# Kernel optimization log

Measured on AMD Instinct MI355X. Metric: run time of the kernel, lower is better.

The kernel has to match this reference:

```python
"""Two layers of a bidirectional hybrid encoder trunk, applied with the same weights to two request groups.

Inputs:
  x_prompt (BATCH, SEQ, D_MODEL), x_sample (DEC_BATCH, DEC_SEQ, D_MODEL): residual streams
  c_prompt (BATCH, D_MODEL), c_sample (DEC_BATCH, D_MODEL): per-sequence conditioning vectors
Outputs:
  (y_prompt (BATCH, SEQ, D_MODEL), y_sample (DEC_BATCH, DEC_SEQ, D_MODEL))

Layer pattern: even layers = [2-D neighbourhood attention | multi-scale pooling] as parallel head groups,
odd layers = [windowed GQA with sink | short gated conv] as parallel head groups; each followed by a SwiGLU FFN.
All sub-layers: RMSNorm pre-norm, adaLN shift/scale/gate from c, plain residual add. Final RMSNorm.
"""
import jax, jax.numpy as jnp
from jax import lax

D_MODEL = 1024
BATCH = 4
SEQ = 4096
DEPTH = 2
DEC_BATCH = 2
DEC_SEQ = 16384

HEAD_DIM = 64
MIX_WIDTH = D_MODEL
NA_HEADS = (MIX_WIDTH // 2) // HEAD_DIM
NA_WIDTH = NA_HEADS * HEAD_DIM
GRID_W = 64
NA_WIN_ROWS = 8
NA_WIN_COLS = 16
POOL_WIDTH = MIX_WIDTH - NA_WIDTH
POOL_WINDOWS = (2, 4, 8, 16)
POOL_GROUPS = len(POOL_WINDOWS)
POOL_GROUP_DIM = POOL_WIDTH // POOL_GROUPS
EVEN_IN = 3 * NA_WIDTH + POOL_WIDTH
SWA_HEADS = 8
SWA_KV_HEADS = 2
SWA_WIDTH = SWA_HEADS * HEAD_DIM
SWA_KV_WIDTH = SWA_KV_HEADS * HEAD_DIM
SWA_WINDOW = 128
SWA_BLOCK = 128
CONV_WIDTH = MIX_WIDTH - SWA_WIDTH
CONV_K = 3
ODD_IN = SWA_WIDTH + 2 * SWA_KV_WIDTH + 3 * CONV_WIDTH
D_FF = -(-(8 * D_MODEL) // (3 * 256)) * 256
ROPE_THETA = 10000.0
EPS = 1e-6
N_EVEN = (DEPTH + 1) // 2
N_ODD = DEPTH // 2


def _rmsnorm(x, g):
    xf = x.astype(jnp.float32)
    y = xf * lax.rsqrt(jnp.mean(xf * xf, axis=-1, keepdims=True) + EPS)
    return (y * g.astype(jnp.float32)).astype(x.dtype)


def _modulate(h, shift, scale):
    return h * (1 + scale[:, None, :]) + shift[:, None, :]


def _rope(x):
    L = x.shape[1]
    inv = 1.0 / (ROPE_THETA ** (jnp.arange(0, HEAD_DIM, 2, dtype=jnp.float32) / HEAD_DIM))
    ang = jnp.arange(L, dtype=jnp.float32)[:, None] * inv[None, :]
    cos = jnp.cos(ang)[None, :, None, :]
    sin = jnp.sin(ang)[None, :, None, :]
    x1, x2 = jnp.split(x.astype(jnp.float32), 2, axis=-1)
    out = jnp.concatenate([x1 * cos - x2 * sin, x1 * sin + x2 * cos], axis=-1)
    return out.astype(x.dtype)


def _neighbourhood_attention(q, k, v, rpb):
    B, L, H, Dh = q.shape
    rows = L // GRID_W
    wr = min(NA_WIN_ROWS, rows)
    r = jnp.arange(rows)
    row_start = jnp.clip(r - wr // 2, 0, rows - wr)
    key_rows = row_start[:, None] + jnp.arange(wr)[None, :]
    cq = jnp.arange(GRID_W)
    col_start = jnp.clip(cq - NA_WIN_COLS // 2, 0, GRID_W - NA_WIN_COLS)
    kc = jnp.arange(GRID_W)
    col_ok = (kc[None, :] >= col_start[:, None]) & (kc[None, :] < col_start[:, None] + NA_WIN_COLS)
    qg = q.reshape(B, rows, GRID_W, H, Dh)
    kg = k.reshape(B, rows, GRID_W, H, Dh)[:, key_rows]
    vg = v.reshape(B, rows, GRID_W, H, Dh)[:, key_rows]
    s = jnp.einsum('brqhd,brikhd->bhrqik', qg, kg).astype(jnp.float32) * (Dh ** -0.5)
    dr = key_rows - r[:, None] + (NA_WIN_ROWS - 1)
    dc = jnp.clip(kc[None, :] - cq[:, None], -(NA_WIN_COLS - 1), NA_WIN_COLS - 1) + (NA_WIN_COLS - 1)
    bias = rpb.astype(jnp.float32)[:, dr][..., dc]
    bias = bias.transpose(0, 1, 3, 2, 4)
    s = jnp.where(col_ok[None, None, None, :, None, :], s + bias[None], -jnp.inf)
    p = jax.nn.softmax(s.reshape(B, H, rows, GRID_W, wr * GRID_W), axis=-1)
    p = p.reshape(B, H, rows, GRID_W, wr, GRID_W).astype(v.dtype)
    out = jnp.einsum('bhrqik,brikhd->brqhd', p, vg)
    return out.reshape(B, L, H * Dh)


def _multiscale_pool(u, w_grp, scale):
    B, L, _ = u.shape
    ug = u.reshape(B, L, POOL_GROUPS, POOL_GROUP_DIM)
    cs = jnp.cumsum(ug.astype(jnp.float32), axis=1)
    cs = jnp.pad(cs, ((0, 0), (1, 0), (0, 0), (0, 0)))
    t = jnp.arange(L)
    pooled = []
    for g, w in enumerate(POOL_WINDOWS):
        lo = jnp.clip(t - w // 2, 0, L)
        hi = jnp.clip(t - w // 2 + w, 0, L)
        csg = cs[:, :, g]
        cnt = (hi - lo).astype(jnp.float32)[None, :, None]
        pooled.append((csg[:, hi] - csg[:, lo]) / cnt)
    mixed = jnp.stack(pooled, axis=2) - ug.astype(jnp.float32)
    y = jnp.einsum('blgc,gce->blge', mixed.astype(u.dtype), w_grp)
    return y.reshape(B, L, POOL_WIDTH) * scale


def _window_gqa_sink(q, k, v, sink):
    B, L, Hq, Dh = q.shape
    Hkv = k.shape[2]
    G = Hq // Hkv
    nb = L // SWA_BLOCK
    qb = q.reshape(B, nb, SWA_BLOCK, Hkv, G, Dh)
    pad = ((0, 0), (SWA_BLOCK, SWA_BLOCK), (0, 0), (0, 0))
    kp = jnp.pad(k, pad)
    vp = jnp.pad(v, pad)
    idx = jnp.arange(nb)[:, None] * SWA_BLOCK + jnp.arange(3 * SWA_BLOCK)[None, :]
    kb = kp[:, idx]
    vb = vp[:, idx]
    s = jnp.einsum('bnqhgd,bnkhd->bhgnqk', qb, kb).astype(jnp.float32) * (Dh ** -0.5)
    qpos = jnp.arange(nb)[:, None] * SWA_BLOCK + jnp.arange(SWA_BLOCK)[None, :]
    kpos = idx - SWA_BLOCK
    ok = (jnp.abs(qpos[:, :, None] - kpos[:, None, :]) <= SWA_WINDOW) & (kpos >= 0)[:, None, :] & (kpos < L)[:, None, :]
    s = jnp.where(ok[None, None, None], s, -jnp.inf)
    sink_l = sink.astype(jnp.float32).reshape(Hkv, G)[None, :, :, None, None, None]
    m = jnp.maximum(jnp.max(s, axis=-1, keepdims=True), sink_l)
    e = jnp.exp(s - m)
    p = e / (jnp.sum(e, axis=-1, keepdims=True) + jnp.exp(sink_l - m))
    out = jnp.einsum('bhgnqk,bnkhd->bnqhgd', p.astype(v.dtype), vb)
    return out.reshape(B, L, Hq * Dh)


def _gated_short_conv(bg, cg, xin, w, b):
    u = cg * xin
    L = u.shape[1]
    up = jnp.pad(u, ((0, 0), (CONV_K // 2, CONV_K // 2), (0, 0)))
    conv = b
    for j in range(CONV_K):
        conv = conv + up[:, j:j + L] * w[j]
    return bg * conv


def _even_mixer(h, w_in, rpb, pool_w, pool_scale, w_out):
    B, L, _ = h.shape
    z = h @ w_in
    q, k, v, u = jnp.split(z, [NA_WIDTH, 2 * NA_WIDTH, 3 * NA_WIDTH], axis=-1)
    shp = (B, L, NA_HEADS, HEAD_DIM)
    a = _neighbourhood_attention(q.reshape(shp), k.reshape(shp), v.reshape(shp), rpb)
    p = _multiscale_pool(u, pool_w, pool_scale)
    return jnp.concatenate([a, p], axis=-1) @ w_out


def _odd_mixer(h, w_in, sink, conv_w, conv_b, w_out):
    B, L, _ = h.shape
    z = h @ w_in
    s1 = SWA_WIDTH
    s2 = s1 + SWA_KV_WIDTH
    s3 = s2 + SWA_KV_WIDTH
    s4 = s3 + CONV_WIDTH
    s5 = s4 + CONV_WIDTH
    q, k, v, bg, cg, xin = jnp.split(z, [s1, s2, s3, s4, s5], axis=-1)
    q = _rope(q.reshape(B, L, SWA_HEADS, HEAD_DIM))
    k = _rope(k.reshape(B, L, SWA_KV_HEADS, HEAD_DIM))
    v = v.reshape(B, L, SWA_KV_HEADS, HEAD_DIM)
    a = _window_gqa_sink(q, k, v, sink)
    d = _gated_short_conv(bg, cg, xin, conv_w, conv_b)
    return jnp.concatenate([a, d], axis=-1) @ w_out


def _swiglu(h, w1, w3, w2):
    return (jax.nn.silu(h @ w1) * (h @ w3)) @ w2


def _trunk(x, c, ada_w, ada_b, norm_g, final_g, ffn_w1, ffn_w3, ffn_w2,
           even_w_in, na_rpb, pool_w, pool_scale, even_w_out,
           odd_w_in, swa_sink, conv_w, conv_b, odd_w_out):
    c_act = jax.nn.silu(c)
    for i in range(DEPTH):
        mod = c_act @ ada_w[i] + ada_b[i]
        sh1, sc1, g1, sh2, sc2, g2 = jnp.split(mod, 6, axis=-1)
        h = _modulate(_rmsnorm(x, norm_g[i, 0]), sh1, sc1)
        j = i // 2
        if i % 2 == 0:
            mix = _even_mixer(h, even_w_in[j], na_rpb[j], pool_w[j], pool_scale[j], even_w_out[j])
        else:
            mix = _odd_mixer(h, odd_w_in[j], swa_sink[j], conv_w[j], conv_b[j], odd_w_out[j])
        x = x + g1[:, None, :] * mix
        h = _modulate(_rmsnorm(x, norm_g[i, 1]), sh2, sc2)
        x = x + g2[:, None, :] * _swiglu(h, ffn_w1[i], ffn_w3[i], ffn_w2[i])
    return _rmsnorm(x, final_g)


def setup_inputs(seed: int = 0) -> dict:
    key = jax.random.key(seed)
    ks = jax.random.split(key, 24)
    f32 = jnp.float32
    n = lambda k, s: jax.random.normal(k, s, dtype=f32)
    D = D_MODEL
    return {
        "x_prompt": n(ks[0], (BATCH, SEQ, D)),
        "x_sample": n(ks[1], (DEC_BATCH, DEC_SEQ, D)),
        "c_prompt": n(ks[2], (BATCH, D)),
        "c_sample": n(ks[3], (DEC_BATCH, D)),
        "ada_w": n(ks[4], (DEPTH, D, 6 * D)) * (0.5 * D ** -0.5),
        "ada_b": n(ks[5], (DEPTH, 6 * D)) * 0.01,
        "norm_g": 1.0 + 0.01 * n(ks[6], (DEPTH, 2, D)),
        "final_g": 1.0 + 0.01 * n(ks[7], (D,)),
        "ffn_w1": n(ks[8], (DEPTH, D, D_FF)) * D ** -0.5,
        "ffn_w3": n(ks[9], (DEPTH, D, D_FF)) * D ** -0.5,
        "ffn_w2": n(ks[10], (DEPTH, D_FF, D)) * D_FF ** -0.5,
        "even_w_in": n(ks[11], (N_EVEN, D, EVEN_IN)) * D ** -0.5,
        "na_rpb": n(ks[12], (N_EVEN, NA_HEADS, 2 * NA_WIN_ROWS - 1, 2 * NA_WIN_COLS - 1)) * 0.1,
        "pool_w": n(ks[13], (N_EVEN, POOL_GROUPS, POOL_GROUP_DIM, POOL_GROUP_DIM)) * POOL_GROUP_DIM ** -0.5,
        "pool_scale": 1.0 + 0.02 * n(ks[14], (N_EVEN, POOL_WIDTH)),
        "even_w_out": n(ks[15], (N_EVEN, MIX_WIDTH, D)) * MIX_WIDTH ** -0.5,
        "odd_w_in": n(ks[16], (N_ODD, D, ODD_IN)) * D ** -0.5,
        "swa_sink": n(ks[17], (N_ODD, SWA_HEADS)) * 0.5,
        "conv_w": n(ks[18], (N_ODD, CONV_K, CONV_WIDTH)) * CONV_K ** -0.5,
        "conv_b": n(ks[19], (N_ODD, CONV_WIDTH)) * 0.01,
        "odd_w_out": n(ks[20], (N_ODD, MIX_WIDTH, D)) * MIX_WIDTH ** -0.5,
    }


def reference(x_prompt, x_sample, c_prompt, c_sample, ada_w, ada_b, norm_g, final_g,
              ffn_w1, ffn_w3, ffn_w2, even_w_in, na_rpb, pool_w, pool_scale, even_w_out,
              odd_w_in, swa_sink, conv_w, conv_b, odd_w_out):
    y_prompt = _trunk(x_prompt, c_prompt, ada_w, ada_b, norm_g, final_g, ffn_w1, ffn_w3, ffn_w2,
                      even_w_in, na_rpb, pool_w, pool_scale, even_w_out,
                      odd_w_in, swa_sink, conv_w, conv_b, odd_w_out)
    y_sample = _trunk(x_sample, c_sample, ada_w, ada_b, norm_g, final_g, ffn_w1, ffn_w3, ffn_w2,
                      even_w_in, na_rpb, pool_w, pool_scale, even_w_out,
                      odd_w_in, swa_sink, conv_w, conv_b, odd_w_out)
    return (y_prompt, y_sample)
```

## Files before the change

### kernel.hip

```cpp
#include <hip/hip_runtime.h>
#include <hip/hip_cooperative_groups.h>
#include <cstdio>
#include <cstdint>
namespace cg = cooperative_groups;
namespace pg8 {
#define PG8_LAS __attribute__((address_space(3)))
typedef unsigned short bf16_t;
typedef short bf16x8 __attribute__((ext_vector_type(8)));
typedef float f32x4 __attribute__((ext_vector_type(4)));
typedef unsigned u32x4 __attribute__((ext_vector_type(4)));
constexpr int BM = 256, BK = 64, HALF = 128, HTB = HALF * BK * 2  , STAGE_BYTES = 8 * HTB, NXCD = 8, WGM = 8;

__host__ __device__ __forceinline__ int lds_byte(int r, int c) { const int st = (r >> 4) * 2 + (c >> 5), rr = r & 15, cc = c & 31, ob = rr * 64 + cc * 2; return st * 1024 + (ob ^ (((ob >> 9) & 1) << 5)); }
__host__ __device__ __forceinline__ void stage_rc(int b, int& R, int& C) { const int st = b / 1024, sb = b % 1024, swz = sb ^ (((sb >> 9) & 1) << 5); R = (st >> 1) * 16 + swz / 64; C = (st & 1) * 32 + (swz % 64) / 2; }
__host__ __device__ __forceinline__ int perm32(int rho) { const int n = rho >> 4, i = rho & 15; return 8 * (i >> 2) + 4 * n + (i & 3); }

struct Unit { int pm, pn; };
struct Gemm { const bf16_t* A; const bf16_t* Bt; int M, N, K; };

struct StaticOrder {
    int nM, nN, nwg, G, c;
    __host__ __device__ void init(int M, int N, int G_, int c_) { nM = M / BM; nN = N / BM; nwg = nM * nN; G = G_; c = c_; }
    __host__ __device__ bool next(int i, Unit& u) const {
        const long L = (long)i * G + c; if (L >= nwg) return false;
        int wgid = (int)L; { const int q = nwg / NXCD, r = nwg % NXCD, xcd = wgid % NXCD, off = wgid / NXCD; wgid = (xcd < r ? xcd * (q + 1) : r * (q + 1) + (xcd - r) * q) + off; }
        const int nig = WGM * nN, gid = wgid / nig, fm = gid * WGM, gsz = (nM - fm) < WGM ? (nM - fm) : WGM;
        u.pm = fm + ((wgid % nig) % gsz); u.pn = (wgid % nig) / gsz; return true;
    }
    __device__ __forceinline__ void a_ready(const Unit&) const {}
    __device__ __forceinline__ void done(const Unit&) const {}
};

typedef float f32x2_t __attribute__((ext_vector_type(2))); typedef __bf16 bf16x2_t __attribute__((ext_vector_type(2)));
__device__ __forceinline__ unsigned cvt_pk_bf16(float lo, float hi) { f32x2_t v = {lo, hi}; bf16x2_t b = __builtin_convertvector(v, bf16x2_t); return __builtin_bit_cast(unsigned, b); }

struct EpiBf16R {
    static constexpr bool PERM = true, AFTER_DRAIN = false;
    bf16_t* O; int ldc; int rope_cols; const float* cosT; const float* sinT;
    __device__ __forceinline__ void operator()(const f32x4 (&acc)[2][2][4][2], const Unit& u, int wr, int wc, int fr, int fq) const {
        const int row0 = u.pm * BM + wr * 64 + fr; const int col0 = u.pn * BM + wc * 32 + 8 * fq;
#pragma unroll
        for (int ai = 0; ai < 2; ++ai)
#pragma unroll
            for (int m = 0; m < 4; ++m) { const int row = row0 + ai * HALF + m * 16; bf16_t* rowp = O + (size_t)row * ldc + col0; const int pos = row & 16383 & (row < 16384 ? 4095 : 16383);
#pragma unroll
                for (int bj = 0; bj < 2; ++bj) { f32x4 v0 = acc[ai][bj][m][0], v1 = acc[ai][bj][m][1];
                    const int c = col0 + bj * HALF;
                    if (c < rope_cols) { const int i0 = (c & 63) >> 1; const f32x4 cs = *(const f32x4*)(cosT + (size_t)pos * 32 + i0), sn = *(const f32x4*)(sinT + (size_t)pos * 32 + i0);
                        f32x4 w0, w1;
                        w0[0] = v0[0] * cs[0] - v0[1] * sn[0]; w0[1] = v0[0] * sn[0] + v0[1] * cs[0];
                        w0[2] = v0[2] * cs[1] - v0[3] * sn[1]; w0[3] = v0[2] * sn[1] + v0[3] * cs[1];
                        w1[0] = v1[0] * cs[2] - v1[1] * sn[2]; w1[1] = v1[0] * sn[2] + v1[1] * cs[2];
                        w1[2] = v1[2] * cs[3] - v1[3] * sn[3]; w1[3] = v1[2] * sn[3] + v1[3] * cs[3];
                        v0 = w0; v1 = w1; }
                    u32x4 w; w.x = cvt_pk_bf16(v0[0], v0[1]); w.y = cvt_pk_bf16(v0[2], v0[3]); w.z = cvt_pk_bf16(v1[0], v1[1]); w.w = cvt_pk_bf16(v1[2], v1[3]);
                    *(u32x4*)(rowp + bj * HALF) = w; } }
    }
};
__device__ __forceinline__ float silu_f(float x) { return x * __builtin_amdgcn_rcpf(1.0f + __builtin_amdgcn_exp2f(-1.4426950408889634f * x)); }
struct EpiSwiGLU {
    static constexpr bool PERM = true, AFTER_DRAIN = false;
    bf16_t* O; int ldc;
    __device__ __forceinline__ void operator()(const f32x4 (&acc)[2][2][4][2], const Unit& u, int wr, int wc, int fr, int fq) const {
        const int row0 = u.pm * BM + wr * 64 + fr; const int col0 = u.pn * HALF + wc * 32 + 8 * fq;
#pragma unroll
        for (int ai = 0; ai < 2; ++ai)
#pragma unroll
            for (int m = 0; m < 4; ++m) { bf16_t* rowp = O + (size_t)(row0 + ai * HALF + m * 16) * ldc + col0;
                const f32x4 g0 = acc[ai][0][m][0], g1 = acc[ai][0][m][1], u0 = acc[ai][1][m][0], u1 = acc[ai][1][m][1];
                u32x4 w; w.x = cvt_pk_bf16(silu_f(g0[0]) * u0[0], silu_f(g0[1]) * u0[1]); w.y = cvt_pk_bf16(silu_f(g0[2]) * u0[2], silu_f(g0[3]) * u0[3]);
                w.z = cvt_pk_bf16(silu_f(g1[0]) * u1[0], silu_f(g1[1]) * u1[1]); w.w = cvt_pk_bf16(silu_f(g1[2]) * u1[2], silu_f(g1[3]) * u1[3]);
                *(u32x4*)rowp = w; }
    }
};
struct EpiRes {
    static constexpr bool PERM = false, AFTER_DRAIN = false;
    const float* srcA; const float* srcB; float* out; const float* gate;
    __device__ __forceinline__ void operator()(const f32x4 (&acc)[2][2][4][2], const Unit& u, int wr, int wc, int fr, int fq) const {
        const int rbase = u.pm * BM; const int row0 = rbase + wr * 64 + fr, col0 = u.pn * BM + wc * 32 + 4 * fq;
        const int b = rbase < 16384 ? (rbase >> 12) : 4 + ((rbase - 16384) >> 14);
        const float* src = rbase < 16384 ? srcA : srcB - (size_t)16384 * 1024;
        const float* g = gate + (size_t)b * 6144 + col0;
        f32x4 gv[2][2];
#pragma unroll
        for (int bj = 0; bj < 2; ++bj)
#pragma unroll
            for (int n = 0; n < 2; ++n) gv[bj][n] = *(const f32x4*)(g + bj * HALF + n * 16);
#pragma unroll
        for (int ai = 0; ai < 2; ++ai)
#pragma unroll
            for (int m = 0; m < 4; ++m) { const size_t off = (size_t)(row0 + ai * HALF + m * 16) * 1024 + col0;
#pragma unroll
                for (int bj = 0; bj < 2; ++bj)
#pragma unroll
                    for (int n = 0; n < 2; ++n) { const f32x4 s = *(const f32x4*)(src + off + bj * HALF + n * 16); *(f32x4*)(out + off + bj * HALF + n * 16) = s + gv[bj][n] * acc[ai][bj][m][n]; } }
    }
};

template <class Epi, class Sched, bool ALIGN_EPI = false, bool SP2 = false>
__device__ __forceinline__ void gemm_phase(PG8_LAS unsigned char* lds, const Gemm g, const Sched& S, const Epi& E) {
    int tid_ = threadIdx.x; asm volatile("" : "+v"(tid_));
    const int tid = tid_, wid = __builtin_amdgcn_readfirstlane(tid >> 6), lane = tid & 63, wr = wid >> 2, wc = wid & 3, fr = lane & 15, fq = lane >> 4;
    const int K = g.K, nt = K / BK;
    unsigned voffA[2], voffB[2];
#pragma unroll
    for (int i = 0; i < 2; ++i) { int R, C; stage_rc(tid * 16 + i * 8192, R, C); const int Rb = Epi::PERM ? ((R & ~31) + perm32(R & 31)) : R;
        voffA[i] = (unsigned)(R * K + C) * 2u; voffB[i] = (unsigned)(Rb * K + C) * 2u; }
    const size_t kstep = (size_t)(BK * 2);
    const size_t hstep = (size_t)HALF * K * 2;
    const size_t tstep = 2 * hstep;
    const unsigned ldsw = (unsigned)wid * 1024u;
    const int aoff = lds_byte(wr * 64 + fr, fq * 8), boff = lds_byte(wc * 32 + fr, fq * 8);
#define PG8_SA(b, h) (((b) * 2 + (h)) * HTB)
#define PG8_SB(b, h) ((4 + (b) * 2 + (h)) * HTB)
#define PG8_STAGE(bufoff, gbase, voff) do { _Pragma("unroll") for (int _i = 0; _i < 2; ++_i) \
        __builtin_amdgcn_global_load_lds((const unsigned*)((const char*)(gbase) + (voff)[_i]), (PG8_LAS unsigned*)(lds + (bufoff) + ldsw + _i * 8192), 16, 0, 0); } while (0)
#define PG8_LDA(dst, b, h) do { _Pragma("unroll") for (int m = 0; m < 4; ++m) _Pragma("unroll") for (int k = 0; k < 2; ++k) dst[m][k] = *(const PG8_LAS bf16x8*)(lds + PG8_SA(b, h) + aoff + m * 2048 + k * 1024); } while (0)
#define PG8_LDB(dst, b, h) do { _Pragma("unroll") for (int n = 0; n < 2; ++n) _Pragma("unroll") for (int k = 0; k < 2; ++k) dst[n][k] = *(const PG8_LAS bf16x8*)(lds + PG8_SB(b, h) + boff + n * 2048 + k * 1024); } while (0)
#define PG8_MMA(ai, bj, At, Bt) do { __builtin_amdgcn_s_setprio(1); _Pragma("unroll") for (int m = 0; m < 4; ++m) _Pragma("unroll") for (int n = 0; n < 2; ++n) _Pragma("unroll") for (int k = 0; k < 2; ++k) \
        acc[ai][bj][m][n] = __builtin_amdgcn_mfma_f32_16x16x32_bf16(Bt[n][k], At[m][k], acc[ai][bj][m][n], 0, 0, 0); __builtin_amdgcn_s_setprio(0); } while (0)
#define PG8_WAIT_V(n) asm volatile("s_waitcnt vmcnt(" #n ")" ::: "memory")
#define PG8_WAIT_L(n) asm volatile("s_waitcnt lgkmcnt(" #n ")" ::: "memory")
#define PG8_BAR __builtin_amdgcn_s_barrier()
#define PG8_SCHED __builtin_amdgcn_sched_barrier(0)
    Unit cur, nxt; int ui = 0;
    if (!S.next(0, cur)) return;
    f32x4 acc[2][2][4][2];
#pragma unroll
    for (int a = 0; a < 2; ++a)
#pragma unroll
        for (int b = 0; b < 2; ++b)
#pragma unroll
            for (int m = 0; m < 4; ++m)
#pragma unroll
                for (int n = 0; n < 2; ++n) acc[a][b][m][n] = (f32x4){0.f, 0.f, 0.f, 0.f};
    bf16x8 At[4][2], B0[2][2], B1[2][2];
    const char* cA = (const char*)g.A + (size_t)cur.pm * tstep; const char* cB = (const char*)g.Bt + (size_t)cur.pn * tstep;
    S.a_ready(cur);
    if constexpr (SP2) {
        PG8_STAGE(PG8_SB(0, 0), cB, voffB); PG8_STAGE(PG8_SB(0, 1), cB + hstep, voffB); PG8_STAGE(PG8_SA(0, 0), cA, voffA); PG8_STAGE(PG8_SA(0, 1), cA + hstep, voffA);
        if (wr == 1) PG8_BAR;
        PG8_WAIT_V(2); PG8_BAR;
        PG8_STAGE(PG8_SB(1, 0), cB + kstep, voffB); PG8_STAGE(PG8_SA(1, 0), cA + kstep, voffA); PG8_STAGE(PG8_SB(1, 1), cB + hstep + kstep, voffB);
        PG8_WAIT_V(6); PG8_BAR;
    } else {
        PG8_STAGE(PG8_SB(0, 0), cB, voffB); PG8_STAGE(PG8_SA(0, 0), cA, voffA); PG8_STAGE(PG8_SB(0, 1), cB + hstep, voffB); PG8_STAGE(PG8_SA(0, 1), cA + hstep, voffA);
        if (wr == 1) PG8_BAR;
        PG8_WAIT_V(4); PG8_BAR;
        PG8_STAGE(PG8_SB(1, 0), cB + kstep, voffB); PG8_STAGE(PG8_SA(1, 0), cA + kstep, voffA); PG8_STAGE(PG8_SB(1, 1), cB + hstep + kstep, voffB);
        PG8_WAIT_V(6); PG8_BAR;
    }
    for (;;) {
        const bool has_next = S.next(ui + 1, nxt);
        const char* nA = has_next ? (const char*)g.A + (size_t)nxt.pm * tstep : cA; const char* nB = has_next ? (const char*)g.Bt + (size_t)nxt.pn * tstep : cB;
        for (int t = 0; t < nt; t += 2) {
            const bool last = (t == nt - 2);
            const char* a1 = cA + (size_t)(t + 1) * kstep;
            const char* a2 = last ? nA : cA + (size_t)(t + 2) * kstep; const char* b2 = last ? nB : cB + (size_t)(t + 2) * kstep;
            const char* a3 = a2 + kstep; const char* b3 = b2 + kstep;
            if (last && has_next) S.a_ready(nxt);
            if constexpr (SP2) {
            PG8_LDB(B0, 0, 0); PG8_LDB(B1, 0, 1); PG8_SCHED; PG8_LDA(At, 0, 0); PG8_STAGE(PG8_SA(1, 1), a1 + hstep, voffA);
            PG8_WAIT_V(8); PG8_WAIT_L(0); PG8_BAR; PG8_MMA(0, 0, At, B0); PG8_MMA(0, 1, At, B1); PG8_BAR; PG8_SCHED;
            PG8_LDA(At, 0, 1); PG8_STAGE(PG8_SB(0, 0), b2, voffB); PG8_STAGE(PG8_SB(0, 1), b2 + hstep, voffB); PG8_STAGE(PG8_SA(0, 0), a2, voffA);
            PG8_WAIT_V(8); PG8_WAIT_L(0); PG8_BAR; PG8_MMA(1, 0, At, B0); PG8_MMA(1, 1, At, B1); PG8_BAR; PG8_SCHED;
            PG8_LDB(B0, 1, 0); PG8_LDB(B1, 1, 1); PG8_SCHED; PG8_LDA(At, 1, 0); PG8_STAGE(PG8_SA(0, 1), a2 + hstep, voffA);
            PG8_WAIT_V(8); PG8_WAIT_L(0); PG8_BAR; PG8_MMA(0, 0, At, B0); PG8_MMA(0, 1, At, B1); PG8_BAR; PG8_SCHED;
            PG8_LDA(At, 1, 1); PG8_STAGE(PG8_SB(1, 0), b3, voffB); PG8_STAGE(PG8_SB(1, 1), b3 + hstep, voffB); PG8_STAGE(PG8_SA(1, 0), a3, voffA);
            PG8_WAIT_V(8); PG8_WAIT_L(0); PG8_BAR; PG8_MMA(1, 0, At, B0); PG8_MMA(1, 1, At, B1); PG8_BAR; PG8_SCHED;
            } else {
            PG8_LDB(B0, 0, 0); PG8_SCHED; PG8_LDA(At, 0, 0); PG8_STAGE(PG8_SA(1, 1), a1 + hstep, voffA);
            PG8_WAIT_L(8); PG8_BAR; PG8_WAIT_L(0); PG8_MMA(0, 0, At, B0); PG8_BAR; PG8_SCHED;
            PG8_LDB(B1, 0, 1); PG8_STAGE(PG8_SB(0, 0), b2, voffB);
            PG8_BAR; PG8_WAIT_L(0); PG8_MMA(0, 1, At, B1); PG8_BAR;
            PG8_LDA(At, 0, 1); PG8_STAGE(PG8_SA(0, 0), a2, voffA);
            PG8_BAR; PG8_WAIT_L(0); PG8_MMA(1, 0, At, B0); PG8_BAR; PG8_SCHED;
            PG8_STAGE(PG8_SB(0, 1), b2 + hstep, voffB);
            PG8_WAIT_V(6); PG8_BAR; PG8_MMA(1, 1, At, B1); PG8_BAR;
            PG8_LDB(B0, 1, 0); PG8_SCHED; PG8_LDA(At, 1, 0); PG8_STAGE(PG8_SA(0, 1), a2 + hstep, voffA);
            PG8_WAIT_L(8); PG8_BAR; PG8_WAIT_L(0); PG8_MMA(0, 0, At, B0); PG8_BAR; PG8_SCHED;
            PG8_LDB(B1, 1, 1); PG8_STAGE(PG8_SB(1, 0), b3, voffB);
            PG8_BAR; PG8_WAIT_L(0); PG8_MMA(0, 1, At, B1); PG8_BAR;
            PG8_LDA(At, 1, 1); PG8_STAGE(PG8_SA(1, 0), a3, voffA);
            PG8_BAR; PG8_WAIT_L(0); PG8_MMA(1, 0, At, B0); PG8_BAR; PG8_SCHED;
            PG8_STAGE(PG8_SB(1, 1), b3 + hstep, voffB);
            PG8_WAIT_V(6); PG8_BAR; PG8_MMA(1, 1, At, B1); PG8_BAR;
            }
        }
        if constexpr (ALIGN_EPI) { if (wr == 0) PG8_BAR; }
        if constexpr (!Epi::AFTER_DRAIN) { E(acc, cur, wr, wc, fr, fq); S.done(cur); }
        if (!has_next) break;
#pragma unroll
        for (int a = 0; a < 2; ++a)
#pragma unroll
            for (int b = 0; b < 2; ++b)
#pragma unroll
                for (int m = 0; m < 4; ++m)
#pragma unroll
                    for (int n = 0; n < 2; ++n) acc[a][b][m][n] = (f32x4){0.f, 0.f, 0.f, 0.f};
        cur = nxt; cA = nA; cB = nB; ++ui;
        if constexpr (ALIGN_EPI) { if (wr == 1) PG8_BAR; }
    }
    PG8_WAIT_V(0);
    if constexpr (!ALIGN_EPI) { if (wr == 0) PG8_BAR; }
    PG8_BAR;
    if constexpr (Epi::AFTER_DRAIN) { E.fused(acc, cur, wr, wc, fr, fq, lds, wid, lane); S.done(cur); }
#undef PG8_SA
#undef PG8_SB
#undef PG8_STAGE
#undef PG8_LDA
#undef PG8_LDB
#undef PG8_MMA
#undef PG8_WAIT_V
#undef PG8_WAIT_L
#undef PG8_BAR
#undef PG8_SCHED
}
}

constexpr int D = 1024, TP = 16384, TS = 32768, T = TP + TS, LP = 4096, LS = 16384, NB = 6, DFF = 2816;
constexpr int EVEN_IN = 2048, ODD_IN = 2304;
constexpr float EPS = 1e-6f, LOG2E = 1.4426950408889634f;
constexpr int NWAVES = 8;
constexpr size_t MiB = 1u << 20;
constexpr size_t WS_MOD = 0;
constexpr size_t WS_CTL = 512 * 1024;
constexpr size_t WS_COS = 1 * MiB, WS_SIN = 3 * MiB;
constexpr size_t WS_WINE = 6 * MiB;
constexpr size_t WS_WOE = 10 * MiB;
constexpr size_t WS_WINO = 12 * MiB;
constexpr size_t WS_WOO = 17 * MiB;
constexpr size_t WS_W13 = 19 * MiB;
constexpr size_t WS_W2 = 41 * MiB;
constexpr size_t WS_PW = 52 * MiB;
constexpr size_t WS_HA = 54 * MiB;
constexpr size_t WS_ZR = 150 * MiB;
constexpr size_t WS_END = 414 * MiB;
constexpr int LDS_BYTES = 147456;

#define LAS __attribute__((address_space(3)))
typedef unsigned short bf16;
typedef unsigned v4u __attribute__((ext_vector_type(4)));
typedef unsigned v2u __attribute__((ext_vector_type(2)));
typedef float f32x4 __attribute__((ext_vector_type(4)));
typedef float f32x16 __attribute__((ext_vector_type(16)));
typedef short bf16x8 __attribute__((ext_vector_type(8)));
typedef short s16x4 __attribute__((ext_vector_type(4)));
#define LDS_WAIT() asm volatile("s_waitcnt lgkmcnt(0)" ::: "memory")
__device__ __forceinline__ unsigned f2bf(float f) { unsigned u = __builtin_bit_cast(unsigned, f); return (u + 0x7fffu + ((u >> 16) & 1u)) >> 16; }
__device__ __forceinline__ unsigned pk2(float lo, float hi) { return f2bf(lo) | (f2bf(hi) << 16); }
__device__ __forceinline__ float bflo(unsigned w) { return __builtin_bit_cast(float, w << 16); }
__device__ __forceinline__ float bfhi(unsigned w) { return __builtin_bit_cast(float, w & 0xffff0000u); }
__device__ __forceinline__ float wave_sum(float v) {
#pragma unroll
    for (int o = 1; o < 64; o <<= 1) v += __shfl_xor(v, o);
    return v;
}
__device__ __forceinline__ int crow(int r, int hi) { return (r & 3) + 8 * (r >> 2) + 4 * hi; }

struct Args {
    const float *x_p, *x_s, *c_p, *c_s, *ada_w, *ada_b, *norm_g, *final_g, *w1, *w3, *w2, *even_w_in, *rpb, *pool_w, *pool_scale, *even_w_out,
                *odd_w_in, *sink, *conv_w, *conv_b, *odd_w_out;
    float* out; unsigned char* ws;
};

template <class RowMap>
__device__ __forceinline__ void p0_transpose_item(const float* W, int K, int N, bf16* WT, LAS float* scr, int item, int lane, RowMap rowmap) {
    const int nblk = N / 32, kb = item / nblk, nb = item % nblk, k0 = 64 * kb, n0 = 32 * nb;
#pragma unroll 8
    for (int i = 0; i < 32; ++i) { const int kk = 2 * i + (lane >> 5); scr[kk * 33 + (lane & 31)] = W[(size_t)(k0 + kk) * N + n0 + (lane & 31)]; }
    LDS_WAIT(); asm volatile("" ::: "memory");
    const int c = lane & 7;
#pragma unroll
    for (int j = 0; j < 4; ++j) { const int n = (lane >> 3) + 8 * j; const LAS float* s = scr + (8 * c) * 33 + n;
        v4u o; o.x = pk2(s[0 * 33], s[1 * 33]); o.y = pk2(s[2 * 33], s[3 * 33]); o.z = pk2(s[4 * 33], s[5 * 33]); o.w = pk2(s[6 * 33], s[7 * 33]);
        *(v4u*)(WT + (size_t)rowmap(n0 + n) * K + k0 + 8 * c) = o; }
    LDS_WAIT(); asm volatile("" ::: "memory");
}
struct MapId { __device__ __forceinline__ int operator()(int n) const { return n; } };
struct MapRope { __device__ __forceinline__ int operator()(int n) const { if (n >= 640) return n; const int d = n & 63; return (n & ~63) + ((d & 31) << 1) + (d >> 5); } };
struct MapW1 { __device__ __forceinline__ int operator()(int n) const { return ((n >> 7) << 8) + (n & 127); } };
struct MapW3 { __device__ __forceinline__ int operator()(int n) const { return ((n >> 7) << 8) + 128 + (n & 127); } };

__device__ __forceinline__ int batch_of(int row) { return row < TP ? (row >> 12) : 4 + ((row - TP) >> 14); }

__device__ __forceinline__ void norm_row(const float* xrow, const float* gam, const float* sh, const float* sc, bf16* orow, int lane) {
    const f32x4* xr = (const f32x4*)xrow + lane;
    f32x4 v[4]; float s = 0.f;
#pragma unroll
    for (int j = 0; j < 4; ++j) { v[j] = xr[64 * j]; s += (v[j].x * v[j].x + v[j].y * v[j].y) + (v[j].z * v[j].z + v[j].w * v[j].w); }
    const float rstd = 1.f / sqrtf(wave_sum(s) * (1.f / D) + EPS);
    unsigned long long* o8 = (unsigned long long*)orow + lane;
#pragma unroll
    for (int j = 0; j < 4; ++j) { const f32x4 g = ((const f32x4*)gam)[lane + 64 * j], a = ((const f32x4*)sc)[lane + 64 * j], b = ((const f32x4*)sh)[lane + 64 * j];
        const f32x4 y = (v[j] * rstd) * g * (a + 1.0f) + b;
        o8[64 * j] = (unsigned long long)pk2(y.x, y.y) | ((unsigned long long)pk2(y.z, y.w) << 32); }
}
__device__ __forceinline__ void norm_phase(const Args& A, const float* srcA, const float* srcB, int layer, int which, int gw, int NGW, int lane) {
    const float* mod = (const float*)(A.ws + WS_MOD) + (size_t)layer * NB * 6144 + which * 3072;
    const float* gam = A.norm_g + (layer * 2 + which) * D;
    bf16* H = (bf16*)(A.ws + WS_HA);
    for (int m = gw; m < T; m += NGW) {
        const int b = batch_of(m); const float* xrow = m < TP ? srcA + (size_t)m * D : srcB + (size_t)(m - TP) * D;
        norm_row(xrow, gam, mod + (size_t)b * 6144, mod + (size_t)b * 6144 + 1024, H + (size_t)m * D, lane);
    }
}

#define MFMA32(a, b, c) __builtin_amdgcn_mfma_f32_32x32x16_bf16((a), (b), (c), 0, 0, 0)
template <class SF>
__device__ __forceinline__ void flash_tile(const bf16* Kp, const bf16* Vp, int ldz, LAS unsigned char* vt, const bf16x8 (&qf)[4], float& m, float& l, f32x16 (&o)[2], int lane, const SF& sf) {
    const int r32 = lane & 31, hi = lane >> 5;
    bf16x8 kf[4];
#pragma unroll
    for (int ds = 0; ds < 4; ++ds) kf[ds] = *(const bf16x8*)(Kp + (size_t)r32 * ldz + 16 * ds + 8 * hi);
    v4u vld[4];
#pragma unroll
    for (int i = 0; i < 4; ++i) vld[i] = *(const v4u*)(Vp + (size_t)((lane >> 3) + 8 * i) * ldz + (lane & 7) * 8);
    f32x16 p = {};
#pragma unroll
    for (int ds = 0; ds < 4; ++ds) p = MFMA32(kf[ds], qf[ds], p);
#pragma unroll
    for (int i = 0; i < 4; ++i) *(LAS v4u*)(vt + ((lane >> 3) + 8 * i) * 128 + (lane & 7) * 16) = vld[i];
    float mx = -INFINITY;
#pragma unroll
    for (int r = 0; r < 16; ++r) { p[r] = sf(p[r], r); mx = fmaxf(mx, p[r]); }
    mx = fmaxf(mx, __shfl_xor(mx, 32));
    const float mnew = fmaxf(m, mx), alpha = __builtin_amdgcn_exp2f(m - mnew);
    float rs = 0.f;
#pragma unroll
    for (int r = 0; r < 16; ++r) { p[r] = __builtin_amdgcn_exp2f(p[r] - mnew); rs += p[r]; }
    l = l * alpha + rs; m = mnew;
#pragma unroll
    for (int r = 0; r < 16; ++r) { o[0][r] *= alpha; o[1][r] *= alpha; }
    bf16x8 pb[2];
#pragma unroll
    for (int s = 0; s < 2; ++s) { v4u w; w.x = pk2(p[8 * s], p[8 * s + 1]); w.y = pk2(p[8 * s + 2], p[8 * s + 3]); w.z = pk2(p[8 * s + 4], p[8 * s + 5]); w.w = pk2(p[8 * s + 6], p[8 * s + 7]); pb[s] = __builtin_bit_cast(bf16x8, w); }
    LDS_WAIT();
    const int i16 = lane & 15, q4 = i16 >> 2, p4 = i16 & 3, blk = (lane >> 4) & 1;
#pragma unroll
    for (int dh = 0; dh < 2; ++dh)
#pragma unroll
        for (int s = 0; s < 2; ++s) {
            const LAS unsigned char* a0 = vt + (16 * s + 4 * hi + q4) * 128 + (32 * dh + 16 * blk) * 2 + 8 * p4;
            const s16x4 lo = __builtin_bit_cast(s16x4, __builtin_amdgcn_ds_read_tr16_b64_v4i16((LAS s16x4*)a0));
            const s16x4 hh = __builtin_bit_cast(s16x4, __builtin_amdgcn_ds_read_tr16_b64_v4i16((LAS s16x4*)(a0 + 8 * 128)));
            const bf16x8 vf = __builtin_shufflevector(lo, hh, 0, 1, 2, 3, 4, 5, 6, 7);
            o[dh] = MFMA32(vf, pb[s], o[dh]);
        }
    LDS_WAIT();
}
__device__ __forceinline__ void flash_store(bf16* orow, const f32x16 (&o)[2], float l, int lane) {
    const int hi = lane >> 5; const float inv = 1.0f / (l + __shfl_xor(l, 32));
#pragma unroll
    for (int dh = 0; dh < 2; ++dh)
#pragma unroll
        for (int g = 0; g < 4; ++g) { v2u w; w.x = pk2(o[dh][4 * g] * inv, o[dh][4 * g + 1] * inv); w.y = pk2(o[dh][4 * g + 2] * inv, o[dh][4 * g + 3] * inv);
            *(v2u*)(orow + 32 * dh + 8 * g + 4 * hi) = w; }
}

__device__ __forceinline__ void p0_phase(const Args& A, LAS unsigned char* lds, int tid, int lane, int wave, int G) {
    float* mod = (float*)(A.ws + WS_MOD);
    {
        LAS float* cact = (LAS float*)lds;
        LAS float* part = (LAS float*)(lds + 24576);
        for (int i = tid; i < NB * D; i += NWAVES * 64) { const int b = i >> 10, k = i & 1023; const float c = b < 4 ? A.c_p[b * D + k] : A.c_s[(b - 4) * D + k]; cact[i] = c / (1.0f + __expf(-c)); }
        __syncthreads();
        for (int cb = blockIdx.x; cb < 2 * 6144 / 64; cb += G) {
            const int layer = cb / 96, j = (cb % 96) * 64 + lane; const float* w = A.ada_w + (size_t)layer * D * 6144 + j;
            float acc[NB] = {0.f, 0.f, 0.f, 0.f, 0.f, 0.f};
            const int k0 = wave * 128;
#pragma unroll 16
            for (int k = 0; k < 128; ++k) { const float wv = w[(size_t)(k0 + k) * 6144];
#pragma unroll
                for (int b = 0; b < NB; ++b) acc[b] += cact[b * D + k0 + k] * wv; }
#pragma unroll
            for (int b = 0; b < NB; ++b) part[(wave * NB + b) * 64 + lane] = acc[b];
            __syncthreads();
            if (wave < NB) { float s = A.ada_b[layer * 6144 + j];
#pragma unroll
                for (int w8 = 0; w8 < NWAVES; ++w8) s += part[(w8 * NB + wave) * 64 + lane];
                mod[((size_t)layer * NB + wave) * 6144 + j] = s; }
            __syncthreads();
        }
    }
    const int gw = blockIdx.x * NWAVES + wave, NGW = G * NWAVES;
    {
        float* cosT = (float*)(A.ws + WS_COS); float* sinT = (float*)(A.ws + WS_SIN);
        for (int i = blockIdx.x * NWAVES * 64 + tid; i < 16384 * 32; i += G * NWAVES * 64) {
            const int pos = i >> 5, k = i & 31; const float inv = 1.0f / powf(10000.0f, (float)(2 * k) / 64.0f); const float ang = (float)pos * inv;
            double s, c; sincos((double)ang, &s, &c); cosT[i] = (float)c; sinT[i] = (float)s; }
    }
    {
        LAS float* scr = (LAS float*)(lds + 65536 + wave * 8704);
        constexpr int I_WINE = 16 * 64, I_WO = 16 * 32, I_WINO = 16 * 72, I_W1 = 16 * 88, I_W2 = 44 * 32, I_PW = 2 * 4;
        constexpr int NITEMS = I_WINE + 2 * I_WO + I_WINO + 4 * I_W1 + 2 * I_W2 + 4 * I_PW;
        bf16* ws16 = (bf16*)A.ws;
        for (int it = gw; it < NITEMS; it += NGW) {
            int r = it;
            if (r < I_WINE) { p0_transpose_item(A.even_w_in, D, EVEN_IN, (bf16*)(A.ws + WS_WINE), scr, r, lane, MapId()); continue; } r -= I_WINE;
            if (r < I_WO) { p0_transpose_item(A.even_w_out, D, D, (bf16*)(A.ws + WS_WOE), scr, r, lane, MapId()); continue; } r -= I_WO;
            if (r < I_WO) { p0_transpose_item(A.odd_w_out, D, D, (bf16*)(A.ws + WS_WOO), scr, r, lane, MapId()); continue; } r -= I_WO;
            if (r < I_WINO) { p0_transpose_item(A.odd_w_in, D, ODD_IN, (bf16*)(A.ws + WS_WINO), scr, r, lane, MapRope()); continue; } r -= I_WINO;
            if (r < 2 * I_W1) { const int l = r / I_W1; p0_transpose_item(A.w1 + (size_t)l * D * DFF, D, DFF, (bf16*)(A.ws + WS_W13) + (size_t)l * 5632 * D, scr, r % I_W1, lane, MapW1()); continue; } r -= 2 * I_W1;
            if (r < 2 * I_W1) { const int l = r / I_W1; p0_transpose_item(A.w3 + (size_t)l * D * DFF, D, DFF, (bf16*)(A.ws + WS_W13) + (size_t)l * 5632 * D, scr, r % I_W1, lane, MapW3()); continue; } r -= 2 * I_W1;
            if (r < 2 * I_W2) { const int l = r / I_W2; p0_transpose_item(A.w2 + (size_t)l * DFF * D, DFF, D, (bf16*)(A.ws + WS_W2) + (size_t)l * D * DFF, scr, r % I_W2, lane, MapId()); continue; } r -= 2 * I_W2;
            { const int g = r / I_PW; p0_transpose_item(A.pool_w + (size_t)g * 128 * 128, 128, 128, (bf16*)(A.ws + WS_PW) + (size_t)g * 128 * 128, scr, r % I_PW, lane, MapId()); }
        }
        (void)ws16;
    }
}

struct SfNA { const LAS float* rp; int cq, cs, kc0, hi;
    __device__ __forceinline__ float operator()(float p, int r) const { const int kc = kc0 + crow(r, hi); const bool ok = (kc >= cs) && (kc < cs + 16); int dc = kc - cq + 15; dc = dc < 0 ? 0 : (dc > 30 ? 30 : dc);
        return ok ? (p * 0.125f + rp[dc]) * LOG2E : -INFINITY; } };
__device__ __forceinline__ void even_mixer_phase(const Args& A, LAS unsigned char* lds, int tid, int lane, int wave, int G) {
    const bf16* Z = (const bf16*)(A.ws + WS_ZR); bf16* AO = (bf16*)(A.ws + WS_HA);
    LAS float* rpb = (LAS float*)lds;
    for (int i = tid; i < 8 * 15 * 31; i += NWAVES * 64) rpb[i] = A.rpb[i];
    __syncthreads();
    LAS unsigned char* vt = lds + 16384 + wave * 4096;
    const int gw = blockIdx.x * NWAVES + wave, NGW = G * NWAVES; const int r32 = lane & 31, hi = lane >> 5;
    constexpr int NTT = T / 32;
#pragma unroll 1
    for (int it = gw; it < NTT * 8; it += NGW) {
        const int hh = it / NTT, tt = it % NTT, t0 = tt * 32;
        const int L = t0 < TP ? LP : LS, rows = L / 64, pos0 = t0 & (L - 1), sb = t0 - pos0;
        const int r = pos0 >> 6, cq = (pos0 & 63) + r32; int cs = cq - 8; cs = cs < 0 ? 0 : (cs > 48 ? 48 : cs);
        int rs = r - 4; rs = rs < 0 ? 0 : (rs > rows - 8 ? rows - 8 : rs);
        bf16x8 qf[4];
#pragma unroll
        for (int ds = 0; ds < 4; ++ds) qf[ds] = *(const bf16x8*)(Z + (size_t)(t0 + r32) * EVEN_IN + hh * 64 + 16 * ds + 8 * hi);
        float m = -1e30f, l = 0.f; f32x16 o[2]; o[0] = f32x16{}; o[1] = f32x16{};
#pragma unroll 1
        for (int i = 0; i < 8; ++i) { const int kr = rs + i, dr = kr - r + 7;
#pragma unroll 1
            for (int ct = 0; ct < 2; ++ct) { const size_t tk0 = (size_t)sb + kr * 64 + ct * 32;
                SfNA sf{rpb + (hh * 15 + dr) * 31, cq, cs, ct * 32, hi};
                flash_tile(Z + tk0 * EVEN_IN + 512 + hh * 64, Z + tk0 * EVEN_IN + 1024 + hh * 64, EVEN_IN, vt, qf, m, l, o, lane, sf); } }
        flash_store(AO + (size_t)(t0 + r32) * D + hh * 64, o, l, lane);
    }
    const bf16* PW = (const bf16*)(A.ws + WS_PW);
#pragma unroll 1
    for (int it = gw; it < NTT * 4; it += NGW) {
        const int g = it / NTT, tt = it % NTT, t0 = tt * 32, w = 2 << g, half = w >> 1;
        const int L = t0 < TP ? LP : LS, pos0 = t0 & (L - 1), sb = t0 - pos0, pos = pos0 + r32;
        const int lo = pos - half < 0 ? 0 : pos - half, hiw = pos + half > L ? L : pos + half; const float rc = 1.0f / (float)(hiw - lo);
        const bf16* ub = Z + 1536 + g * 128 + 8 * hi;
        bf16x8 bfr[8];
#pragma unroll
        for (int ks = 0; ks < 8; ++ks) {
            float sm[8] = {0.f, 0.f, 0.f, 0.f, 0.f, 0.f, 0.f, 0.f};
            for (int j = 0; j < w; ++j) { const int tp = pos - half + j; if (tp >= 0 && tp < L) { const v4u v = *(const v4u*)(ub + (size_t)(sb + tp) * EVEN_IN + 16 * ks);
                sm[0] += bflo(v.x); sm[1] += bfhi(v.x); sm[2] += bflo(v.y); sm[3] += bfhi(v.y); sm[4] += bflo(v.z); sm[5] += bfhi(v.z); sm[6] += bflo(v.w); sm[7] += bfhi(v.w); } }
            const v4u u = *(const v4u*)(ub + (size_t)(sb + pos) * EVEN_IN + 16 * ks);
            v4u mx; mx.x = pk2(sm[0] * rc - bflo(u.x), sm[1] * rc - bfhi(u.x)); mx.y = pk2(sm[2] * rc - bflo(u.y), sm[3] * rc - bfhi(u.y));
            mx.z = pk2(sm[4] * rc - bflo(u.z), sm[5] * rc - bfhi(u.z)); mx.w = pk2(sm[6] * rc - bflo(u.w), sm[7] * rc - bfhi(u.w));
            bfr[ks] = __builtin_bit_cast(bf16x8, mx);
        }
#pragma unroll
        for (int et = 0; et < 4; ++et) { f32x16 acc = {};
#pragma unroll
            for (int ks = 0; ks < 8; ++ks) { const bf16x8 af = *(const bf16x8*)(PW + (size_t)g * 16384 + (size_t)(32 * et + r32) * 128 + 16 * ks + 8 * hi); acc = MFMA32(af, bfr[ks], acc); }
            bf16* orow = AO + (size_t)(t0 + r32) * D + 512 + g * 128 + 32 * et; const float* scl = A.pool_scale + g * 128 + 32 * et;
#pragma unroll
            for (int q = 0; q < 4; ++q) { const f32x4 sv = *(const f32x4*)(scl + 8 * q + 4 * hi); v2u wv; wv.x = pk2(acc[4 * q] * sv.x, acc[4 * q + 1] * sv.y); wv.y = pk2(acc[4 * q + 2] * sv.z, acc[4 * q + 3] * sv.w);
                *(v2u*)(orow + 8 * q + 4 * hi) = wv; } }
    }
}

struct SfSWA { int mode, qi, hi;
    __device__ __forceinline__ float operator()(float p, int r) const { const int ki = crow(r, hi); const bool ok = mode == 0 || (mode < 0 ? ki >= qi : ki <= qi); return ok ? p * (0.125f * LOG2E) : -INFINITY; } };
__device__ __forceinline__ void odd_mixer_phase(const Args& A, LAS unsigned char* lds, int tid, int lane, int wave, int G) {
    const bf16* Z = (const bf16*)(A.ws + WS_ZR); bf16* AO = (bf16*)(A.ws + WS_HA);
    LAS unsigned char* vt = lds + 16384 + wave * 4096;
    const int gw = blockIdx.x * NWAVES + wave, NGW = G * NWAVES; const int r32 = lane & 31, hi = lane >> 5;
    constexpr int NTT = T / 32;
#pragma unroll 1
    for (int it = gw; it < NTT * 8; it += NGW) {
        const int hq = it / NTT, tt = it % NTT, t0 = tt * 32, kvh = hq >> 2;
        const int L = t0 < TP ? LP : LS, pos0 = t0 & (L - 1), sb = t0 - pos0;
        bf16x8 qf[4];
#pragma unroll
        for (int ds = 0; ds < 4; ++ds) qf[ds] = *(const bf16x8*)(Z + (size_t)(t0 + r32) * ODD_IN + hq * 64 + 16 * ds + 8 * hi);
        float m = A.sink[hq] * LOG2E, l = hi == 0 ? 1.0f : 0.0f; f32x16 o[2]; o[0] = f32x16{}; o[1] = f32x16{};
#pragma unroll 1
        for (int jt = -4; jt <= 4; ++jt) { const int kp0 = pos0 + 32 * jt; if (kp0 < 0 || kp0 >= L) continue;
            const size_t tk0 = (size_t)sb + kp0; SfSWA sf{jt == -4 ? -1 : (jt == 4 ? 1 : 0), r32, hi};
            flash_tile(Z + tk0 * ODD_IN + 512 + kvh * 64, Z + tk0 * ODD_IN + 640 + kvh * 64, ODD_IN, vt, qf, m, l, o, lane, sf); }
        flash_store(AO + (size_t)(t0 + r32) * D + hq * 64, o, l, lane);
    }
    for (size_t i = (size_t)blockIdx.x * NWAVES * 64 + tid; i < (size_t)T * 64; i += (size_t)G * NWAVES * 64) {
        const int t = (int)(i >> 6), c = (int)(i & 63) * 8; const int L = t < TP ? LP : LS, pos = t & (L - 1);
        const bf16* zr = Z + (size_t)t * ODD_IN; const v4u bg = *(const v4u*)(zr + 768 + c);
        float cv[8]; { const f32x4 b0 = *(const f32x4*)(A.conv_b + c), b1 = *(const f32x4*)(A.conv_b + c + 4); cv[0] = b0.x; cv[1] = b0.y; cv[2] = b0.z; cv[3] = b0.w; cv[4] = b1.x; cv[5] = b1.y; cv[6] = b1.z; cv[7] = b1.w; }
#pragma unroll
        for (int j = 0; j < 3; ++j) { const int tp = pos + j - 1; if (tp < 0 || tp >= L) continue;
            const bf16* zp = zr + (ptrdiff_t)(j - 1) * ODD_IN; const v4u cgv = *(const v4u*)(zp + 1280 + c), xv = *(const v4u*)(zp + 1792 + c);
            const f32x4 w0 = *(const f32x4*)(A.conv_w + j * 512 + c), w1 = *(const f32x4*)(A.conv_w + j * 512 + c + 4);
            cv[0] += w0.x * (bflo(cgv.x) * bflo(xv.x)); cv[1] += w0.y * (bfhi(cgv.x) * bfhi(xv.x)); cv[2] += w0.z * (bflo(cgv.y) * bflo(xv.y)); cv[3] += w0.w * (bfhi(cgv.y) * bfhi(xv.y));
            cv[4] += w1.x * (bflo(cgv.z) * bflo(xv.z)); cv[5] += w1.y * (bfhi(cgv.z) * bfhi(xv.z)); cv[6] += w1.z * (bflo(cgv.w) * bflo(xv.w)); cv[7] += w1.w * (bfhi(cgv.w) * bfhi(xv.w)); }
        v4u o; o.x = pk2(bflo(bg.x) * cv[0], bfhi(bg.x) * cv[1]); o.y = pk2(bflo(bg.y) * cv[2], bfhi(bg.y) * cv[3]); o.z = pk2(bflo(bg.z) * cv[4], bfhi(bg.z) * cv[5]); o.w = pk2(bflo(bg.w) * cv[6], bfhi(bg.w) * cv[7]);
        *(v4u*)(AO + (size_t)t * D + 512 + c) = o;
    }
}

#define XB_TMO      128
#define XB_XCNT(j)  (256  + 64 * (j))
#define XB_XSUB(j)  (1280 + 64 * (j))
#define XB_XGEN(j)  (2304 + 64 * (j))
#define XB_TOP      3328
#define XB_TOPGEN   3392
#define XCD_BAR_WORDS 3456
#define XB_SPIN_CAP (1u << 18)

__device__ __forceinline__ unsigned xb_ld(unsigned* p)              { return __hip_atomic_load(p, __ATOMIC_RELAXED, __HIP_MEMORY_SCOPE_AGENT); }
__device__ __forceinline__ unsigned xb_add(unsigned* p, unsigned v) { return __hip_atomic_fetch_add(p, v, __ATOMIC_RELAXED, __HIP_MEMORY_SCOPE_AGENT); }
__device__ __forceinline__ unsigned xb_xcc_id() { return (unsigned)__builtin_amdgcn_s_getreg((3 << 11) | 20) & 0xFu; }
#define XB_SPIN(cond, bar) do { unsigned _sp = 0; while (cond) { __builtin_amdgcn_s_sleep(1); \
    if ((++_sp & 255u) == 0u) { if (xb_ld(&(bar)[XB_TMO])) break; if (_sp > XB_SPIN_CAP) { atomicAdd(&(bar)[XB_TMO], 1u); break; } } } } while (0)

struct XcdBarrier {
    unsigned* bar; unsigned x;
    volatile LAS unsigned* st;
};

__device__ __forceinline__ XcdBarrier xcd_barrier_post(unsigned* bar, volatile LAS unsigned* st) {
    XcdBarrier b; b.bar = bar; b.x = xb_xcc_id(); b.st = st;
    if (threadIdx.x == 0) (void)xb_add(&bar[XB_XCNT(b.x)], 1u);
    return b;
}
__device__ __forceinline__ void xcd_barrier_complete(unsigned* bar, unsigned x, unsigned& nloc, unsigned& nx) {
    const unsigned G = gridDim.x * gridDim.y * gridDim.z;
    unsigned sum, cnt, mine, sp = 0u;
    for (;;) {
        sum = 0u; cnt = 0u; mine = 0u;
#pragma unroll
        for (unsigned j = 0; j < 16; ++j) { const unsigned c = xb_ld(&bar[XB_XCNT(j)]); sum += c; cnt += (c > 0u) ? 1u : 0u; mine = (j == x) ? c : mine; }
        if (sum == G) break;
        __builtin_amdgcn_s_sleep(1);
        if ((++sp & 255u) == 0u) { if (xb_ld(&bar[XB_TMO])) break; if (sp > XB_SPIN_CAP) { atomicAdd(&bar[XB_TMO], 1u); break; } }
    }
    nloc = mine > 0u ? mine : 1u; nx = cnt > 0u ? cnt : 1u;
}

__device__ __forceinline__ void xcd_barrier(const XcdBarrier& b) {
    asm volatile("s_waitcnt vmcnt(0)" ::: "memory");
    __syncthreads();
    if (threadIdx.x == 0) {
        unsigned* bar = b.bar;
        __builtin_amdgcn_s_waitcnt(0);
        unsigned nloc = b.st[0], nx = b.st[1];
        if (nloc == 0u) { xcd_barrier_complete(bar, b.x, nloc, nx); b.st[0] = nloc; b.st[1] = nx; }
        const unsigned old = xb_add(&bar[XB_XSUB(b.x)], 1u);
        const unsigned gen = old / nloc;
        if (old + 1u == (gen + 1u) * nloc) {
            __builtin_amdgcn_fence(__ATOMIC_RELEASE, "agent");
            asm volatile("s_waitcnt vmcnt(0)" ::: "memory");
            const unsigned og = xb_add(&bar[XB_TOP], 1u);
            const unsigned tg = og / nx;
            if (og + 1u == (tg + 1u) * nx) xb_add(&bar[XB_TOPGEN], 1u);
            else XB_SPIN(xb_ld(&bar[XB_TOPGEN]) == tg, bar);
            __builtin_amdgcn_fence(__ATOMIC_ACQUIRE, "agent");
            xb_add(&bar[XB_XGEN(b.x)], 1u);
            asm volatile("s_waitcnt vmcnt(0)" ::: "memory");
        } else {
            XB_SPIN(xb_ld(&bar[XB_XGEN(b.x)]) == gen, bar);
            __builtin_amdgcn_fence(__ATOMIC_ACQUIRE, "agent");
            asm volatile("s_waitcnt vmcnt(0)" ::: "memory");
        }
    }
    __syncthreads();
}

__global__ void __launch_bounds__(NWAVES * 64, 2) hybrid_fwd(Args A) {
    extern __shared__ __attribute__((aligned(16))) unsigned char lds_raw[];
    LAS unsigned char* lds = (LAS unsigned char*)lds_raw;
    cg::grid_group grid = cg::this_grid();
    int tid = threadIdx.x, lane = tid & 63, wave = __builtin_amdgcn_readfirstlane(tid >> 6); const int G = gridDim.x;
    int gw = blockIdx.x * NWAVES + wave; const int NGW = G * NWAVES;
    float* const X = A.out; const float* const mod = (const float*)(A.ws + WS_MOD);
    bf16* const HA = (bf16*)(A.ws + WS_HA); bf16* const ZR = (bf16*)(A.ws + WS_ZR);
    const float* cosT = (const float*)(A.ws + WS_COS); const float* sinT = (const float*)(A.ws + WS_SIN);

#define RELAUNDER() do { int t_ = threadIdx.x; asm volatile("" : "+v"(t_)); tid = t_; lane = tid & 63; wave = __builtin_amdgcn_readfirstlane(tid >> 6); gw = blockIdx.x * NWAVES + wave; } while (0)
    p0_phase(A, lds, tid, lane, wave, G);
    { unsigned* bw = (unsigned*)(A.ws + WS_CTL); if (blockIdx.x == 0) for (int i = threadIdx.x; i < XCD_BAR_WORDS; i += NWAVES * 64) __hip_atomic_store(bw + i, 0u, __ATOMIC_RELAXED, __HIP_MEMORY_SCOPE_AGENT); }
    volatile LAS unsigned* bst = (volatile LAS unsigned*)(lds + 143360);
    if (threadIdx.x < 2) bst[threadIdx.x] = 0u;
    grid.sync();
    const XcdBarrier xbar = xcd_barrier_post((unsigned*)(A.ws + WS_CTL), bst);
#pragma unroll 1
    for (int layer = 0; layer < 2; ++layer) {
        const float* srcA = layer == 0 ? A.x_p : X; const float* srcB = layer == 0 ? A.x_s : X + (size_t)TP * D;
        RELAUNDER(); norm_phase(A, srcA, srcB, layer, 0, gw, NGW, lane);
        xcd_barrier(xbar);
        {
            const int N = layer == 0 ? EVEN_IN : ODD_IN;
            pg8::Gemm g{HA, (const bf16*)(A.ws + (layer == 0 ? WS_WINE : WS_WINO)), T, N, D}; pg8::StaticOrder S; S.init(T, N, G, (int)blockIdx.x);
            pg8::EpiBf16R E{ZR, N, layer == 0 ? 0 : 640, cosT, sinT};
            pg8::gemm_phase<pg8::EpiBf16R, pg8::StaticOrder, true, true>(lds, g, S, E);
        }
        xcd_barrier(xbar);
        RELAUNDER();
        if (layer == 0) even_mixer_phase(A, lds, tid, lane, wave, G); else odd_mixer_phase(A, lds, tid, lane, wave, G);
        xcd_barrier(xbar);
        {
            pg8::Gemm g{HA, (const bf16*)(A.ws + (layer == 0 ? WS_WOE : WS_WOO)), T, D, D}; pg8::StaticOrder S; S.init(T, D, G, (int)blockIdx.x);
            pg8::EpiRes E{srcA, srcB, X, mod + (size_t)layer * NB * 6144 + 2048};
            pg8::gemm_phase<pg8::EpiRes, pg8::StaticOrder, true, true>(lds, g, S, E);
        }
        xcd_barrier(xbar);
        RELAUNDER(); norm_phase(A, X, X + (size_t)TP * D, layer, 1, gw, NGW, lane);
        xcd_barrier(xbar);
        {
            pg8::Gemm g{HA, (const bf16*)(A.ws + WS_W13) + (size_t)layer * 5632 * D, T, 5632, D}; pg8::StaticOrder S; S.init(T, 5632, G, (int)blockIdx.x);
            pg8::EpiSwiGLU E{ZR, DFF};
            pg8::gemm_phase<pg8::EpiSwiGLU, pg8::StaticOrder, true, true>(lds, g, S, E);
        }
        xcd_barrier(xbar);
        {
            pg8::Gemm g{ZR, (const bf16*)(A.ws + WS_W2) + (size_t)layer * D * DFF, T, D, DFF}; pg8::StaticOrder S; S.init(T, D, G, (int)blockIdx.x);
            pg8::EpiRes E{X, X + (size_t)TP * D, X, mod + (size_t)layer * NB * 6144 + 5120};
            pg8::gemm_phase<pg8::EpiRes, pg8::StaticOrder, true, true>(lds, g, S, E);
        }
        xcd_barrier(xbar);
    }
    RELAUNDER();
    for (int mrow = gw; mrow < T; mrow += NGW) {
        f32x4* xr = (f32x4*)(X + (size_t)mrow * D) + lane; f32x4 v[4]; float s = 0.f;
#pragma unroll
        for (int j = 0; j < 4; ++j) { v[j] = xr[64 * j]; s += (v[j].x * v[j].x + v[j].y * v[j].y) + (v[j].z * v[j].z + v[j].w * v[j].w); }
        const float rstd = 1.f / sqrtf(wave_sum(s) * (1.f / D) + EPS);
#pragma unroll
        for (int j = 0; j < 4; ++j) xr[64 * j] = (v[j] * rstd) * ((const f32x4*)A.final_g)[lane + 64 * j];
    }
}

extern "C" void kernel_launch(void* const* d_in, const int* in_sizes, int n_in, void* d_out, int out_size, void* d_ws, size_t ws_size, hipStream_t stream) {
    static int grid = 0;
    if (grid == 0) {
        if (n_in != 21 || out_size != T * D || ws_size < WS_END) { fprintf(stderr, "kernel_launch: unexpected shapes (n_in %d out %d ws %zu)\n", n_in, out_size, ws_size); grid = -1; return; }
        int dev = 0, cus = 0, per_cu = 0;
        hipGetDevice(&dev); hipDeviceGetAttribute(&cus, hipDeviceAttributeMultiprocessorCount, dev);
        hipFuncSetAttribute((const void*)hybrid_fwd, hipFuncAttributeMaxDynamicSharedMemorySize, LDS_BYTES);
        if (hipOccupancyMaxActiveBlocksPerMultiprocessor(&per_cu, (const void*)hybrid_fwd, NWAVES * 64, LDS_BYTES) != hipSuccess || per_cu < 1) per_cu = 1;
        (void)hipGetLastError();
        grid = cus * per_cu;
    }
    if (grid < 0) return;
    Args a{};
    const float** p = (const float**)&a;
    for (int i = 0; i < 21; ++i) p[i] = (const float*)d_in[i];
    a.out = (float*)d_out; a.ws = (unsigned char*)d_ws;
    void* args[] = {&a};
    hipError_t e = hipLaunchCooperativeKernel((const void*)hybrid_fwd, dim3(grid), dim3(NWAVES * 64), args, LDS_BYTES, stream);
    if (e != hipSuccess) fprintf(stderr, "cooperative launch failed: %s (grid %d)\n", hipGetErrorString(e), grid);
}
```

Baseline: 3.179 ms.

## Fold RMSNorm and adaLN into GEMM epilogues and pipeline SWA KV loads

Removes the standalone norm phases and their grid barriers. Residual GEMM epilogues now write the gamma/scale-premultiplied bf16 input for the next GEMM and atomically accumulate row sum-of-squares. The consuming GEMM epilogues apply rstd and a precomputed shift·W bias, which a new prologue phase computes per batch. Also double-buffers K/V loads in windowed attention, skips the online-softmax rescale when the max is unchanged, and restructures pooling loops. The cost is an extra workspace buffer, atomics, and bf16 rounding of unnormalised activations, which can change accuracy.

After: 2.989 ms. 6.0% less time.

```diff
diff --git a/kernel.hip b/kernel.hip
--- a/kernel.hip
+++ b/kernel.hip
@@ -34,17 +34,23 @@
 typedef float f32x2_t __attribute__((ext_vector_type(2))); typedef __bf16 bf16x2_t __attribute__((ext_vector_type(2)));
 __device__ __forceinline__ unsigned cvt_pk_bf16(float lo, float hi) { f32x2_t v = {lo, hi}; bf16x2_t b = __builtin_convertvector(v, bf16x2_t); return __builtin_bit_cast(unsigned, b); }
 
+__device__ __forceinline__ int epi_batch(int rbase) { return rbase < 16384 ? (rbase >> 12) : 4 + ((rbase - 16384) >> 14); }
 struct EpiBf16R {
     static constexpr bool PERM = true, AFTER_DRAIN = false;
-    bf16_t* O; int ldc; int rope_cols; const float* cosT; const float* sinT;
+    bf16_t* O; int ldc; int rope_cols; const float* cosT; const float* sinT; const float* ssq; const float* sw; int swld;
     __device__ __forceinline__ void operator()(const f32x4 (&acc)[2][2][4][2], const Unit& u, int wr, int wc, int fr, int fq) const {
         const int row0 = u.pm * BM + wr * 64 + fr; const int col0 = u.pn * BM + wc * 32 + 8 * fq;
+        const float* swp = sw + (size_t)epi_batch(u.pm * BM) * swld + col0;
+        f32x4 swv[2][2];
+#pragma unroll
+        for (int bj = 0; bj < 2; ++bj) { swv[bj][0] = *(const f32x4*)(swp + bj * HALF); swv[bj][1] = *(const f32x4*)(swp + bj * HALF + 4); }
 #pragma unroll
         for (int ai = 0; ai < 2; ++ai)
 #pragma unroll
-            for (int m = 0; m < 4; ++m) { const int row = row0 + ai * HALF + m * 16; bf16_t* rowp = O + (size_t)row * ldc + col0; const int pos = row & 16383 & (row < 16384 ? 4095 : 16383);
-#pragma unroll
-                for (int bj = 0; bj < 2; ++bj) { f32x4 v0 = acc[ai][bj][m][0], v1 = acc[ai][bj][m][1];
+            for (int m = 0; m < 4; ++m) { const int row = row0 + ai * HALF + m * 16; bf16_t* rowp = O + (size_t)row * ldc + col0; const int pos = row & (row < 16384 ? 4095 : 16383);
+                const float rstd = __builtin_amdgcn_rsqf(ssq[row] * (1.0f / 1024.0f) + 1e-6f);
+#pragma unroll
+                for (int bj = 0; bj < 2; ++bj) { f32x4 v0 = acc[ai][bj][m][0] * rstd + swv[bj][0], v1 = acc[ai][bj][m][1] * rstd + swv[bj][1];
                     const int c = col0 + bj * HALF;
                     if (c < rope_cols) { const int i0 = (c & 63) >> 1; const f32x4 cs = *(const f32x4*)(cosT + (size_t)pos * 32 + i0), sn = *(const f32x4*)(sinT + (size_t)pos * 32 + i0);
                         f32x4 w0, w1;
@@ -60,40 +66,47 @@
 __device__ __forceinline__ float silu_f(float x) { return x * __builtin_amdgcn_rcpf(1.0f + __builtin_amdgcn_exp2f(-1.4426950408889634f * x)); }
 struct EpiSwiGLU {
     static constexpr bool PERM = true, AFTER_DRAIN = false;
-    bf16_t* O; int ldc;
+    bf16_t* O; int ldc; const float* ssq; const float* sw;
     __device__ __forceinline__ void operator()(const f32x4 (&acc)[2][2][4][2], const Unit& u, int wr, int wc, int fr, int fq) const {
         const int row0 = u.pm * BM + wr * 64 + fr; const int col0 = u.pn * HALF + wc * 32 + 8 * fq;
+        const float* swp = sw + (size_t)epi_batch(u.pm * BM) * 5632 + u.pn * BM + wc * 32 + 8 * fq;
+        const f32x4 sg0 = *(const f32x4*)(swp), sg1 = *(const f32x4*)(swp + 4), su0 = *(const f32x4*)(swp + HALF), su1 = *(const f32x4*)(swp + HALF + 4);
 #pragma unroll
         for (int ai = 0; ai < 2; ++ai)
 #pragma unroll
-            for (int m = 0; m < 4; ++m) { bf16_t* rowp = O + (size_t)(row0 + ai * HALF + m * 16) * ldc + col0;
-                const f32x4 g0 = acc[ai][0][m][0], g1 = acc[ai][0][m][1], u0 = acc[ai][1][m][0], u1 = acc[ai][1][m][1];
+            for (int m = 0; m < 4; ++m) { const int row = row0 + ai * HALF + m * 16; bf16_t* rowp = O + (size_t)row * ldc + col0;
+                const float rstd = __builtin_amdgcn_rsqf(ssq[row] * (1.0f / 1024.0f) + 1e-6f);
+                const f32x4 g0 = acc[ai][0][m][0] * rstd + sg0, g1 = acc[ai][0][m][1] * rstd + sg1, u0 = acc[ai][1][m][0] * rstd + su0, u1 = acc[ai][1][m][1] * rstd + su1;
                 u32x4 w; w.x = cvt_pk_bf16(silu_f(g0[0]) * u0[0], silu_f(g0[1]) * u0[1]); w.y = cvt_pk_bf16(silu_f(g0[2]) * u0[2], silu_f(g0[3]) * u0[3]);
                 w.z = cvt_pk_bf16(silu_f(g1[0]) * u1[0], silu_f(g1[1]) * u1[1]); w.w = cvt_pk_bf16(silu_f(g1[2]) * u1[2], silu_f(g1[3]) * u1[3]);
                 *(u32x4*)rowp = w; }
     }
 };
-struct EpiRes {
+template <bool FUSE> struct EpiRes {
     static constexpr bool PERM = false, AFTER_DRAIN = false;
     const float* srcA; const float* srcB; float* out; const float* gate;
+    float* ssqn; const float* gpn; bf16_t* xg;
     __device__ __forceinline__ void operator()(const f32x4 (&acc)[2][2][4][2], const Unit& u, int wr, int wc, int fr, int fq) const {
         const int rbase = u.pm * BM; const int row0 = rbase + wr * 64 + fr, col0 = u.pn * BM + wc * 32 + 4 * fq;
-        const int b = rbase < 16384 ? (rbase >> 12) : 4 + ((rbase - 16384) >> 14);
+        const int b = epi_batch(rbase);
         const float* src = rbase < 16384 ? srcA : srcB - (size_t)16384 * 1024;
         const float* g = gate + (size_t)b * 6144 + col0;
-        f32x4 gv[2][2];
+        f32x4 gv[2][2], gpv[2][2];
 #pragma unroll
         for (int bj = 0; bj < 2; ++bj)
 #pragma unroll
-            for (int n = 0; n < 2; ++n) gv[bj][n] = *(const f32x4*)(g + bj * HALF + n * 16);
+            for (int n = 0; n < 2; ++n) { gv[bj][n] = *(const f32x4*)(g + bj * HALF + n * 16); if (FUSE) gpv[bj][n] = *(const f32x4*)(gpn + (size_t)b * 1024 + col0 + bj * HALF + n * 16); }
 #pragma unroll
         for (int ai = 0; ai < 2; ++ai)
 #pragma unroll
-            for (int m = 0; m < 4; ++m) { const size_t off = (size_t)(row0 + ai * HALF + m * 16) * 1024 + col0;
+            for (int m = 0; m < 4; ++m) { const int row = row0 + ai * HALF + m * 16; const size_t off = (size_t)row * 1024 + col0; float s2 = 0.f;
 #pragma unroll
                 for (int bj = 0; bj < 2; ++bj)
 #pragma unroll
-                    for (int n = 0; n < 2; ++n) { const f32x4 s = *(const f32x4*)(src + off + bj * HALF + n * 16); *(f32x4*)(out + off + bj * HALF + n * 16) = s + gv[bj][n] * acc[ai][bj][m][n]; } }
+                    for (int n = 0; n < 2; ++n) { const f32x4 s = *(const f32x4*)(src + off + bj * HALF + n * 16); const f32x4 o = s + gv[bj][n] * acc[ai][bj][m][n]; *(f32x4*)(out + off + bj * HALF + n * 16) = o;
+                        if (FUSE) { s2 += (o[0] * o[0] + o[1] * o[1]) + (o[2] * o[2] + o[3] * o[3]); const f32x4 y = o * gpv[bj][n];
+                            unsigned long long w = (unsigned long long)cvt_pk_bf16(y[0], y[1]) | ((unsigned long long)cvt_pk_bf16(y[2], y[3]) << 32); *(unsigned long long*)(xg + off + bj * HALF + n * 16) = w; } }
+                if (FUSE) { s2 += __shfl_xor(s2, 16); s2 += __shfl_xor(s2, 32); if (fq == 0) __hip_atomic_fetch_add(ssqn + row, s2, __ATOMIC_RELAXED, __HIP_MEMORY_SCOPE_AGENT); } }
     }
 };
 
@@ -235,7 +248,12 @@
 constexpr size_t WS_PW = 52 * MiB;
 constexpr size_t WS_HA = 54 * MiB;
 constexpr size_t WS_ZR = 150 * MiB;
-constexpr size_t WS_END = 414 * MiB;
+constexpr size_t WS_H2 = 414 * MiB;
+constexpr size_t WS_END = 510 * MiB;
+constexpr size_t WS_GP = 640 * 1024;
+constexpr size_t WS_SWIN = 5 * MiB;
+constexpr size_t WS_SWUP = 5 * MiB + 128 * 1024;
+constexpr size_t WS_S = 53 * MiB;
 constexpr int LDS_BYTES = 147456;
 
 #define LAS __attribute__((address_space(3)))
@@ -284,57 +302,93 @@
 
 __device__ __forceinline__ int batch_of(int row) { return row < TP ? (row >> 12) : 4 + ((row - TP) >> 14); }
 
-__device__ __forceinline__ void norm_row(const float* xrow, const float* gam, const float* sh, const float* sc, bf16* orow, int lane) {
+__device__ __forceinline__ void norm_row(const float* xrow, const float* gam, const float* sc, bf16* orow, float* sq, int lane) {
     const f32x4* xr = (const f32x4*)xrow + lane;
     f32x4 v[4]; float s = 0.f;
 #pragma unroll
     for (int j = 0; j < 4; ++j) { v[j] = xr[64 * j]; s += (v[j].x * v[j].x + v[j].y * v[j].y) + (v[j].z * v[j].z + v[j].w * v[j].w); }
-    const float rstd = 1.f / sqrtf(wave_sum(s) * (1.f / D) + EPS);
+    s = wave_sum(s); if (lane == 0) *sq = s;
     unsigned long long* o8 = (unsigned long long*)orow + lane;
 #pragma unroll
-    for (int j = 0; j < 4; ++j) { const f32x4 g = ((const f32x4*)gam)[lane + 64 * j], a = ((const f32x4*)sc)[lane + 64 * j], b = ((const f32x4*)sh)[lane + 64 * j];
-        const f32x4 y = (v[j] * rstd) * g * (a + 1.0f) + b;
+    for (int j = 0; j < 4; ++j) { const f32x4 g = ((const f32x4*)gam)[lane + 64 * j], a = ((const f32x4*)sc)[lane + 64 * j];
+        const f32x4 y = v[j] * g * (a + 1.0f);
         o8[64 * j] = (unsigned long long)pk2(y.x, y.y) | ((unsigned long long)pk2(y.z, y.w) << 32); }
 }
-__device__ __forceinline__ void norm_phase(const Args& A, const float* srcA, const float* srcB, int layer, int which, int gw, int NGW, int lane) {
-    const float* mod = (const float*)(A.ws + WS_MOD) + (size_t)layer * NB * 6144 + which * 3072;
-    const float* gam = A.norm_g + (layer * 2 + which) * D;
-    bf16* H = (bf16*)(A.ws + WS_HA);
+__device__ __forceinline__ void p1_phase(const Args& A, LAS unsigned char* lds, int tid, int lane, int wave, int G) {
+    const float* mod = (const float*)(A.ws + WS_MOD);
+    float* GP = (float*)(A.ws + WS_GP);
+    for (int i = blockIdx.x * NWAVES * 64 + tid; i < 4 * NB * D; i += G * NWAVES * 64) { const int sidx = i / (NB * D), b = (i / D) % NB, k = i & 1023; const int l = sidx >> 1, wh = sidx & 1;
+        GP[i] = A.norm_g[sidx * D + k] * (1.0f + mod[((size_t)l * NB + b) * 6144 + wh * 3072 + 1024 + k]); }
+    LAS float* shv = (LAS float*)lds;
+    LAS float* part = (LAS float*)(lds + 24576);
+    float* SWin = (float*)(A.ws + WS_SWIN); float* SWup = (float*)(A.ws + WS_SWUP);
+    for (int cb = blockIdx.x; cb < 244; cb += G) {
+        const float* W; int N, n0, l, wh, kind; int r = cb;
+        if (r < 32) { kind = 0; l = 0; wh = 0; W = A.even_w_in; N = EVEN_IN; n0 = r * 64; }
+        else if (r < 68) { r -= 32; kind = 1; l = 1; wh = 0; W = A.odd_w_in; N = ODD_IN; n0 = r * 64; }
+        else { r -= 68; const int q = r / 44; l = q >> 1; kind = 2 + (q & 1); wh = 1; W = (kind == 2 ? A.w1 : A.w3) + (size_t)l * D * DFF; N = DFF; n0 = (r % 44) * 64; }
+        __syncthreads();
+        for (int i = tid; i < NB * D; i += NWAVES * 64) { const int b = i >> 10, k = i & 1023; shv[i] = mod[((size_t)l * NB + b) * 6144 + wh * 3072 + k]; }
+        __syncthreads();
+        const int n = n0 + lane; const float* w = W + n; float acc[NB] = {0.f, 0.f, 0.f, 0.f, 0.f, 0.f}; const int k0 = wave * 128;
+#pragma unroll 16
+        for (int k = 0; k < 128; ++k) { const float wv = w[(size_t)(k0 + k) * N];
+#pragma unroll
+            for (int b = 0; b < NB; ++b) acc[b] += shv[b * D + k0 + k] * wv; }
+#pragma unroll
+        for (int b = 0; b < NB; ++b) part[(wave * NB + b) * 64 + lane] = acc[b];
+        __syncthreads();
+        if (wave < NB) { float sm = 0.f;
+#pragma unroll
+            for (int w8 = 0; w8 < NWAVES; ++w8) sm += part[(w8 * NB + wave) * 64 + lane];
+            const int nn = kind == 1 ? MapRope()(n) : (kind == 2 ? MapW1()(n) : (kind == 3 ? MapW3()(n) : n));
+            float* dst = kind < 2 ? SWin + ((size_t)l * NB + wave) * ODD_IN : SWup + ((size_t)l * NB + wave) * 5632; dst[nn] = sm; }
+    }
+    __syncthreads();
+    const int gw = blockIdx.x * NWAVES + wave, NGW = G * NWAVES;
+    bf16* H = (bf16*)(A.ws + WS_HA); float* S0 = (float*)(A.ws + WS_S);
     for (int m = gw; m < T; m += NGW) {
-        const int b = batch_of(m); const float* xrow = m < TP ? srcA + (size_t)m * D : srcB + (size_t)(m - TP) * D;
-        norm_row(xrow, gam, mod + (size_t)b * 6144, mod + (size_t)b * 6144 + 1024, H + (size_t)m * D, lane);
+        const int b = batch_of(m); const float* xrow = m < TP ? A.x_p + (size_t)m * D : A.x_s + (size_t)(m - TP) * D;
+        norm_row(xrow, A.norm_g, mod + (size_t)b * 6144 + 1024, H + (size_t)m * D, S0 + m, lane);
     }
 }
 
 #define MFMA32(a, b, c) __builtin_amdgcn_mfma_f32_32x32x16_bf16((a), (b), (c), 0, 0, 0)
+struct KVFrag { bf16x8 kf[4]; v4u vld[4]; };
+__device__ __forceinline__ void flash_load(KVFrag& f, const bf16* Kp, const bf16* Vp, int ldz, int lane) {
+    const int r32 = lane & 31, hi = lane >> 5;
+#pragma unroll
+    for (int ds = 0; ds < 4; ++ds) f.kf[ds] = *(const bf16x8*)(Kp + (size_t)r32 * ldz + 16 * ds + 8 * hi);
+#pragma unroll
+    for (int i = 0; i < 4; ++i) f.vld[i] = *(const v4u*)(Vp + (size_t)((lane >> 3) + 8 * i) * ldz + (lane & 7) * 8);
+    asm volatile("" ::: "memory");
+}
 template <class SF>
-__device__ __forceinline__ void flash_tile(const bf16* Kp, const bf16* Vp, int ldz, LAS unsigned char* vt, const bf16x8 (&qf)[4], float& m, float& l, f32x16 (&o)[2], int lane, const SF& sf) {
-    const int r32 = lane & 31, hi = lane >> 5;
-    bf16x8 kf[4];
-#pragma unroll
-    for (int ds = 0; ds < 4; ++ds) kf[ds] = *(const bf16x8*)(Kp + (size_t)r32 * ldz + 16 * ds + 8 * hi);
-    v4u vld[4];
-#pragma unroll
-    for (int i = 0; i < 4; ++i) vld[i] = *(const v4u*)(Vp + (size_t)((lane >> 3) + 8 * i) * ldz + (lane & 7) * 8);
+__device__ __forceinline__ void flash_compute(const KVFrag& f, LAS unsigned char* vt, const bf16x8 (&qf)[4], float& m, float& l, f32x16 (&o)[2], int lane, const SF& sf) {
+    const int hi = lane >> 5;
     f32x16 p = {};
 #pragma unroll
-    for (int ds = 0; ds < 4; ++ds) p = MFMA32(kf[ds], qf[ds], p);
-#pragma unroll
-    for (int i = 0; i < 4; ++i) *(LAS v4u*)(vt + ((lane >> 3) + 8 * i) * 128 + (lane & 7) * 16) = vld[i];
+    for (int ds = 0; ds < 4; ++ds) p = MFMA32(f.kf[ds], qf[ds], p);
+#pragma unroll
+    for (int i = 0; i < 4; ++i) *(LAS v4u*)(vt + ((lane >> 3) + 8 * i) * 128 + (lane & 7) * 16) = f.vld[i];
     float mx = -INFINITY;
 #pragma unroll
     for (int r = 0; r < 16; ++r) { p[r] = sf(p[r], r); mx = fmaxf(mx, p[r]); }
     mx = fmaxf(mx, __shfl_xor(mx, 32));
-    const float mnew = fmaxf(m, mx), alpha = __builtin_amdgcn_exp2f(m - mnew);
+    const float mnew = fmaxf(m, mx);
+    if (__builtin_amdgcn_ballot_w64(mnew > m) != 0ull) {
+        const float alpha = __builtin_amdgcn_exp2f(m - mnew); l *= alpha;
+#pragma unroll
+        for (int r = 0; r < 16; ++r) { o[0][r] *= alpha; o[1][r] *= alpha; }
+        m = mnew;
+    }
     float rs = 0.f;
 #pragma unroll
-    for (int r = 0; r < 16; ++r) { p[r] = __builtin_amdgcn_exp2f(p[r] - mnew); rs += p[r]; }
-    l = l * alpha + rs; m = mnew;
-#pragma unroll
-    for (int r = 0; r < 16; ++r) { o[0][r] *= alpha; o[1][r] *= alpha; }
+    for (int r = 0; r < 16; ++r) { p[r] = __builtin_amdgcn_exp2f(p[r] - m); rs += p[r]; }
+    l += rs;
     bf16x8 pb[2];
 #pragma unroll
-    for (int s = 0; s < 2; ++s) { v4u w; w.x = pk2(p[8 * s], p[8 * s + 1]); w.y = pk2(p[8 * s + 2], p[8 * s + 3]); w.z = pk2(p[8 * s + 4], p[8 * s + 5]); w.w = pk2(p[8 * s + 6], p[8 * s + 7]); pb[s] = __builtin_bit_cast(bf16x8, w); }
+    for (int s = 0; s < 2; ++s) { v4u w; w.x = pg8::cvt_pk_bf16(p[8 * s], p[8 * s + 1]); w.y = pg8::cvt_pk_bf16(p[8 * s + 2], p[8 * s + 3]); w.z = pg8::cvt_pk_bf16(p[8 * s + 4], p[8 * s + 5]); w.w = pg8::cvt_pk_bf16(p[8 * s + 6], p[8 * s + 7]); pb[s] = __builtin_bit_cast(bf16x8, w); }
     LDS_WAIT();
     const int i16 = lane & 15, q4 = i16 >> 2, p4 = i16 & 3, blk = (lane >> 4) & 1;
 #pragma unroll
@@ -384,6 +438,7 @@
         }
     }
     const int gw = blockIdx.x * NWAVES + wave, NGW = G * NWAVES;
+    { float* S = (float*)(A.ws + WS_S) + T; for (int i = blockIdx.x * NWAVES * 64 + tid; i < 3 * T; i += G * NWAVES * 64) S[i] = 0.f; }
     {
         float* cosT = (float*)(A.ws + WS_COS); float* sinT = (float*)(A.ws + WS_SIN);
         for (int i = blockIdx.x * NWAVES * 64 + tid; i < 16384 * 32; i += G * NWAVES * 64) {
@@ -410,34 +465,46 @@
     }
 }
 
-struct SfNA { const LAS float* rp; int cq, cs, kc0, hi;
-    __device__ __forceinline__ float operator()(float p, int r) const { const int kc = kc0 + crow(r, hi); const bool ok = (kc >= cs) && (kc < cs + 16); int dc = kc - cq + 15; dc = dc < 0 ? 0 : (dc > 30 ? 30 : dc);
-        return ok ? (p * 0.125f + rp[dc]) * LOG2E : -INFINITY; } };
+struct SfNA { const LAS float* rp; bool rowok; int cq, cs, kc0, hi;
+    __device__ __forceinline__ float operator()(float p, int r) const { const int kc = kc0 + crow(r, hi); const bool ok = rowok && (kc >= cs) && (kc < cs + 16); int dc = kc - cq + 15; dc = dc < 0 ? 0 : (dc > 30 ? 30 : dc);
+        return ok ? p * (0.125f * LOG2E) + rp[dc] : -INFINITY; } };
 __device__ __forceinline__ void even_mixer_phase(const Args& A, LAS unsigned char* lds, int tid, int lane, int wave, int G) {
     const bf16* Z = (const bf16*)(A.ws + WS_ZR); bf16* AO = (bf16*)(A.ws + WS_HA);
     LAS float* rpb = (LAS float*)lds;
-    for (int i = tid; i < 8 * 15 * 31; i += NWAVES * 64) rpb[i] = A.rpb[i];
+    for (int i = tid; i < 8 * 15 * 31; i += NWAVES * 64) rpb[i] = A.rpb[i] * LOG2E;
     __syncthreads();
     LAS unsigned char* vt = lds + 16384 + wave * 4096;
     const int gw = blockIdx.x * NWAVES + wave, NGW = G * NWAVES; const int r32 = lane & 31, hi = lane >> 5;
     constexpr int NTT = T / 32;
 #pragma unroll 1
     for (int it = gw; it < NTT * 8; it += NGW) {
-        const int hh = it / NTT, tt = it % NTT, t0 = tt * 32;
-        const int L = t0 < TP ? LP : LS, rows = L / 64, pos0 = t0 & (L - 1), sb = t0 - pos0;
-        const int r = pos0 >> 6, cq = (pos0 & 63) + r32; int cs = cq - 8; cs = cs < 0 ? 0 : (cs > 48 ? 48 : cs);
-        int rs = r - 4; rs = rs < 0 ? 0 : (rs > rows - 8 ? rows - 8 : rs);
+        const int hh = it / NTT, tt = it % NTT;
+        int sb, rows, rem; if (tt < 512) { sb = (tt >> 7) * LP; rows = 64; rem = tt & 127; } else { const int t2 = tt - 512; sb = TP + (t2 >> 9) * LS; rows = 256; rem = t2 & 511; }
+        const int r0 = (rem >> 2) * 2, c0 = (rem & 3) * 16;
+        const int rq = r0 + (r32 >> 4), cq = c0 + (r32 & 15); int cs = cq - 8; cs = cs < 0 ? 0 : (cs > 48 ? 48 : cs);
+        int rsq = rq - 4; rsq = rsq < 0 ? 0 : (rsq > rows - 8 ? rows - 8 : rsq);
+        int rs0 = r0 - 4; rs0 = rs0 < 0 ? 0 : (rs0 > rows - 8 ? rows - 8 : rs0); int rs1 = r0 - 3; rs1 = rs1 < 0 ? 0 : (rs1 > rows - 8 ? rows - 8 : rs1);
+        const int nkr = rs1 + 8 - rs0;
+        int kc0 = c0 - 8; kc0 = kc0 < 0 ? 0 : (kc0 > 32 ? 32 : kc0);
+        const size_t qtok = (size_t)sb + rq * 64 + cq;
         bf16x8 qf[4];
 #pragma unroll
-        for (int ds = 0; ds < 4; ++ds) qf[ds] = *(const bf16x8*)(Z + (size_t)(t0 + r32) * EVEN_IN + hh * 64 + 16 * ds + 8 * hi);
+        for (int ds = 0; ds < 4; ++ds) qf[ds] = *(const bf16x8*)(Z + qtok * EVEN_IN + hh * 64 + 16 * ds + 8 * hi);
         float m = -1e30f, l = 0.f; f32x16 o[2]; o[0] = f32x16{}; o[1] = f32x16{};
+        const bf16* kbase = Z + ((size_t)sb + rs0 * 64 + kc0) * EVEN_IN + 512 + hh * 64;
+        KVFrag fa, fb;
+        flash_load(fa, kbase, kbase + 512, EVEN_IN, lane);
 #pragma unroll 1
-        for (int i = 0; i < 8; ++i) { const int kr = rs + i, dr = kr - r + 7;
-#pragma unroll 1
-            for (int ct = 0; ct < 2; ++ct) { const size_t tk0 = (size_t)sb + kr * 64 + ct * 32;
-                SfNA sf{rpb + (hh * 15 + dr) * 31, cq, cs, ct * 32, hi};
-                flash_tile(Z + tk0 * EVEN_IN + 512 + hh * 64, Z + tk0 * EVEN_IN + 1024 + hh * 64, EVEN_IN, vt, qf, m, l, o, lane, sf); } }
-        flash_store(AO + (size_t)(t0 + r32) * D + hh * 64, o, l, lane);
+        for (int i = 0; i < nkr; i += 2) {
+            if (i + 1 < nkr) flash_load(fb, kbase + (size_t)(i + 1) * 64 * EVEN_IN, kbase + (size_t)(i + 1) * 64 * EVEN_IN + 512, EVEN_IN, lane);
+            { const int kr = rs0 + i; const bool ok = kr >= rsq && kr < rsq + 8; int dr = kr - rq + 7; dr = dr < 0 ? 0 : (dr > 14 ? 14 : dr);
+              SfNA sf{rpb + (hh * 15 + dr) * 31, ok, cq, cs, kc0, hi}; flash_compute(fa, vt, qf, m, l, o, lane, sf); }
+            if (i + 1 < nkr) {
+                if (i + 2 < nkr) flash_load(fa, kbase + (size_t)(i + 2) * 64 * EVEN_IN, kbase + (size_t)(i + 2) * 64 * EVEN_IN + 512, EVEN_IN, lane);
+                const int kr = rs0 + i + 1; const bool ok = kr >= rsq && kr < rsq + 8; int dr = kr - rq + 7; dr = dr < 0 ? 0 : (dr > 14 ? 14 : dr);
+                SfNA sf{rpb + (hh * 15 + dr) * 31, ok, cq, cs, kc0, hi}; flash_compute(fb, vt, qf, m, l, o, lane, sf); }
+        }
+        flash_store(AO + qtok * D + hh * 64, o, l, lane);
     }
     const bf16* PW = (const bf16*)(A.ws + WS_PW);
 #pragma unroll 1
@@ -446,24 +513,34 @@
         const int L = t0 < TP ? LP : LS, pos0 = t0 & (L - 1), sb = t0 - pos0, pos = pos0 + r32;
         const int lo = pos - half < 0 ? 0 : pos - half, hiw = pos + half > L ? L : pos + half; const float rc = 1.0f / (float)(hiw - lo);
         const bf16* ub = Z + 1536 + g * 128 + 8 * hi;
+        float sm[8][8];
+#pragma unroll
+        for (int ks = 0; ks < 8; ++ks)
+#pragma unroll
+            for (int e = 0; e < 8; ++e) sm[ks][e] = 0.f;
+#pragma unroll 2
+        for (int j = 0; j < w; ++j) { int tp = pos - half + j; const float wt = (tp >= 0 && tp < L) ? 1.0f : 0.0f; tp = tp < 0 ? 0 : (tp >= L ? L - 1 : tp);
+            const bf16* up = ub + (size_t)(sb + tp) * EVEN_IN;
+            v4u v[8];
+#pragma unroll
+            for (int ks = 0; ks < 8; ++ks) v[ks] = *(const v4u*)(up + 16 * ks);
+#pragma unroll
+            for (int ks = 0; ks < 8; ++ks) { sm[ks][0] += wt * bflo(v[ks].x); sm[ks][1] += wt * bfhi(v[ks].x); sm[ks][2] += wt * bflo(v[ks].y); sm[ks][3] += wt * bfhi(v[ks].y);
+                sm[ks][4] += wt * bflo(v[ks].z); sm[ks][5] += wt * bfhi(v[ks].z); sm[ks][6] += wt * bflo(v[ks].w); sm[ks][7] += wt * bfhi(v[ks].w); } }
         bf16x8 bfr[8];
-#pragma unroll
-        for (int ks = 0; ks < 8; ++ks) {
-            float sm[8] = {0.f, 0.f, 0.f, 0.f, 0.f, 0.f, 0.f, 0.f};
-            for (int j = 0; j < w; ++j) { const int tp = pos - half + j; if (tp >= 0 && tp < L) { const v4u v = *(const v4u*)(ub + (size_t)(sb + tp) * EVEN_IN + 16 * ks);
-                sm[0] += bflo(v.x); sm[1] += bfhi(v.x); sm[2] += bflo(v.y); sm[3] += bfhi(v.y); sm[4] += bflo(v.z); sm[5] += bfhi(v.z); sm[6] += bflo(v.w); sm[7] += bfhi(v.w); } }
-            const v4u u = *(const v4u*)(ub + (size_t)(sb + pos) * EVEN_IN + 16 * ks);
-            v4u mx; mx.x = pk2(sm[0] * rc - bflo(u.x), sm[1] * rc - bfhi(u.x)); mx.y = pk2(sm[2] * rc - bflo(u.y), sm[3] * rc - bfhi(u.y));
-            mx.z = pk2(sm[4] * rc - bflo(u.z), sm[5] * rc - bfhi(u.z)); mx.w = pk2(sm[6] * rc - bflo(u.w), sm[7] * rc - bfhi(u.w));
-            bfr[ks] = __builtin_bit_cast(bf16x8, mx);
-        }
+        { const bf16* up = ub + (size_t)(sb + pos) * EVEN_IN;
+#pragma unroll
+          for (int ks = 0; ks < 8; ++ks) { const v4u u = *(const v4u*)(up + 16 * ks);
+            v4u mx; mx.x = pg8::cvt_pk_bf16(sm[ks][0] * rc - bflo(u.x), sm[ks][1] * rc - bfhi(u.x)); mx.y = pg8::cvt_pk_bf16(sm[ks][2] * rc - bflo(u.y), sm[ks][3] * rc - bfhi(u.y));
+            mx.z = pg8::cvt_pk_bf16(sm[ks][4] * rc - bflo(u.z), sm[ks][5] * rc - bfhi(u.z)); mx.w = pg8::cvt_pk_bf16(sm[ks][6] * rc - bflo(u.w), sm[ks][7] * rc - bfhi(u.w));
+            bfr[ks] = __builtin_bit_cast(bf16x8, mx); } }
 #pragma unroll
         for (int et = 0; et < 4; ++et) { f32x16 acc = {};
 #pragma unroll
             for (int ks = 0; ks < 8; ++ks) { const bf16x8 af = *(const bf16x8*)(PW + (size_t)g * 16384 + (size_t)(32 * et + r32) * 128 + 16 * ks + 8 * hi); acc = MFMA32(af, bfr[ks], acc); }
             bf16* orow = AO + (size_t)(t0 + r32) * D + 512 + g * 128 + 32 * et; const float* scl = A.pool_scale + g * 128 + 32 * et;
 #pragma unroll
-            for (int q = 0; q < 4; ++q) { const f32x4 sv = *(const f32x4*)(scl + 8 * q + 4 * hi); v2u wv; wv.x = pk2(acc[4 * q] * sv.x, acc[4 * q + 1] * sv.y); wv.y = pk2(acc[4 * q + 2] * sv.z, acc[4 * q + 3] * sv.w);
+            for (int q = 0; q < 4; ++q) { const f32x4 sv = *(const f32x4*)(scl + 8 * q + 4 * hi); v2u wv; wv.x = pg8::cvt_pk_bf16(acc[4 * q] * sv.x, acc[4 * q + 1] * sv.y); wv.y = pg8::cvt_pk_bf16(acc[4 * q + 2] * sv.z, acc[4 * q + 3] * sv.w);
                 *(v2u*)(orow + 8 * q + 4 * hi) = wv; } }
     }
 }
@@ -483,10 +560,18 @@
 #pragma unroll
         for (int ds = 0; ds < 4; ++ds) qf[ds] = *(const bf16x8*)(Z + (size_t)(t0 + r32) * ODD_IN + hq * 64 + 16 * ds + 8 * hi);
         float m = A.sink[hq] * LOG2E, l = hi == 0 ? 1.0f : 0.0f; f32x16 o[2]; o[0] = f32x16{}; o[1] = f32x16{};
+        int jlo = -(pos0 >> 5); jlo = jlo < -4 ? -4 : jlo; int jhi = (L - 32 - pos0) >> 5; jhi = jhi > 4 ? 4 : jhi;
+        const bf16* kbase = Z + ((size_t)sb + pos0) * ODD_IN + 512 + kvh * 64;
+        KVFrag fa, fb;
+        flash_load(fa, kbase + (ptrdiff_t)jlo * 32 * ODD_IN, kbase + (ptrdiff_t)jlo * 32 * ODD_IN + 128, ODD_IN, lane);
 #pragma unroll 1
-        for (int jt = -4; jt <= 4; ++jt) { const int kp0 = pos0 + 32 * jt; if (kp0 < 0 || kp0 >= L) continue;
-            const size_t tk0 = (size_t)sb + kp0; SfSWA sf{jt == -4 ? -1 : (jt == 4 ? 1 : 0), r32, hi};
-            flash_tile(Z + tk0 * ODD_IN + 512 + kvh * 64, Z + tk0 * ODD_IN + 640 + kvh * 64, ODD_IN, vt, qf, m, l, o, lane, sf); }
+        for (int jt = jlo; jt <= jhi; jt += 2) {
+            if (jt + 1 <= jhi) flash_load(fb, kbase + (ptrdiff_t)(jt + 1) * 32 * ODD_IN, kbase + (ptrdiff_t)(jt + 1) * 32 * ODD_IN + 128, ODD_IN, lane);
+            { SfSWA sf{jt == -4 ? -1 : (jt == 4 ? 1 : 0), r32, hi}; flash_compute(fa, vt, qf, m, l, o, lane, sf); }
+            if (jt + 1 <= jhi) {
+                if (jt + 2 <= jhi) flash_load(fa, kbase + (ptrdiff_t)(jt + 2) * 32 * ODD_IN, kbase + (ptrdiff_t)(jt + 2) * 32 * ODD_IN + 128, ODD_IN, lane);
+                SfSWA sf{jt + 1 == 4 ? 1 : 0, r32, hi}; flash_compute(fb, vt, qf, m, l, o, lane, sf); }
+        }
         flash_store(AO + (size_t)(t0 + r32) * D + hq * 64, o, l, lane);
     }
     for (size_t i = (size_t)blockIdx.x * NWAVES * 64 + tid; i < (size_t)T * 64; i += (size_t)G * NWAVES * 64) {
@@ -589,15 +674,16 @@
     if (threadIdx.x < 2) bst[threadIdx.x] = 0u;
     grid.sync();
     const XcdBarrier xbar = xcd_barrier_post((unsigned*)(A.ws + WS_CTL), bst);
+    RELAUNDER(); p1_phase(A, lds, tid, lane, wave, G);
+    xcd_barrier(xbar);
+    float* const SS = (float*)(A.ws + WS_S); const float* const GP = (const float*)(A.ws + WS_GP); bf16* const H2 = (bf16*)(A.ws + WS_H2);
 #pragma unroll 1
     for (int layer = 0; layer < 2; ++layer) {
         const float* srcA = layer == 0 ? A.x_p : X; const float* srcB = layer == 0 ? A.x_s : X + (size_t)TP * D;
-        RELAUNDER(); norm_phase(A, srcA, srcB, layer, 0, gw, NGW, lane);
-        xcd_barrier(xbar);
         {
             const int N = layer == 0 ? EVEN_IN : ODD_IN;
             pg8::Gemm g{HA, (const bf16*)(A.ws + (layer == 0 ? WS_WINE : WS_WINO)), T, N, D}; pg8::StaticOrder S; S.init(T, N, G, (int)blockIdx.x);
-            pg8::EpiBf16R E{ZR, N, layer == 0 ? 0 : 640, cosT, sinT};
+            pg8::EpiBf16R E{ZR, N, layer == 0 ? 0 : 640, cosT, sinT, SS + (size_t)(layer * 2) * T, (const float*)(A.ws + WS_SWIN) + (size_t)layer * NB * ODD_IN, ODD_IN};
             pg8::gemm_phase<pg8::EpiBf16R, pg8::StaticOrder, true, true>(lds, g, S, E);
         }
         xcd_barrier(xbar);
@@ -606,22 +692,22 @@
         xcd_barrier(xbar);
         {
             pg8::Gemm g{HA, (const bf16*)(A.ws + (layer == 0 ? WS_WOE : WS_WOO)), T, D, D}; pg8::StaticOrder S; S.init(T, D, G, (int)blockIdx.x);
-            pg8::EpiRes E{srcA, srcB, X, mod + (size_t)layer * NB * 6144 + 2048};
-            pg8::gemm_phase<pg8::EpiRes, pg8::StaticOrder, true, true>(lds, g, S, E);
-        }
-        xcd_barrier(xbar);
-        RELAUNDER(); norm_phase(A, X, X + (size_t)TP * D, layer, 1, gw, NGW, lane);
+            pg8::EpiRes<true> E{srcA, srcB, X, mod + (size_t)layer * NB * 6144 + 2048, SS + (size_t)(layer * 2 + 1) * T, GP + (size_t)(layer * 2 + 1) * NB * D, H2};
+            pg8::gemm_phase<pg8::EpiRes<true>, pg8::StaticOrder, true, true>(lds, g, S, E);
+        }
         xcd_barrier(xbar);
         {
-            pg8::Gemm g{HA, (const bf16*)(A.ws + WS_W13) + (size_t)layer * 5632 * D, T, 5632, D}; pg8::StaticOrder S; S.init(T, 5632, G, (int)blockIdx.x);
-            pg8::EpiSwiGLU E{ZR, DFF};
+            pg8::Gemm g{H2, (const bf16*)(A.ws + WS_W13) + (size_t)layer * 5632 * D, T, 5632, D}; pg8::StaticOrder S; S.init(T, 5632, G, (int)blockIdx.x);
+            pg8::EpiSwiGLU E{ZR, DFF, SS + (size_t)(layer * 2 + 1) * T, (const float*)(A.ws + WS_SWUP) + (size_t)layer * NB * 5632};
             pg8::gemm_phase<pg8::EpiSwiGLU, pg8::StaticOrder, true, true>(lds, g, S, E);
         }
         xcd_barrier(xbar);
         {
             pg8::Gemm g{ZR, (const bf16*)(A.ws + WS_W2) + (size_t)layer * D * DFF, T, D, DFF}; pg8::StaticOrder S; S.init(T, D, G, (int)blockIdx.x);
-            pg8::EpiRes E{X, X + (size_t)TP * D, X, mod + (size_t)layer * NB * 6144 + 5120};
-            pg8::gemm_phase<pg8::EpiRes, pg8::StaticOrder, true, true>(lds, g, S, E);
+            if (layer == 0) { pg8::EpiRes<true> E{X, X + (size_t)TP * D, X, mod + (size_t)layer * NB * 6144 + 5120, SS + (size_t)2 * T, GP + (size_t)2 * NB * D, HA};
+                pg8::gemm_phase<pg8::EpiRes<true>, pg8::StaticOrder, true, true>(lds, g, S, E); }
+            else { pg8::EpiRes<false> E{X, X + (size_t)TP * D, X, mod + (size_t)layer * NB * 6144 + 5120, nullptr, nullptr, nullptr};
+                pg8::gemm_phase<pg8::EpiRes<false>, pg8::StaticOrder, true, true>(lds, g, S, E); }
         }
         xcd_barrier(xbar);
     }
```
